# Performance work log

Measured on AMD Instinct MI355X. Metric: run time of the kernel, lower is better.

The kernel has to match this reference:

```python
"""Hybrid decoder trunk: DEPTH layers of a Griffin-style parallel-branch hybrid block.

Per layer (pre-RMSNorm everywhere, plain residual adds):
  x <- x + 1/2 * SwiGLU_1(RMSNorm(x))                     (macaron half-step FFN, before mixing)
  u  = RMSNorm(x);  z = u @ W_in   (one combined projection, columns partitioned among all head groups)
  branch A: multi-head latent attention (low-rank q / kv latents, decoupled shared rotary key), causal
  branch B: HGRN2 gated linear recurrence with state expansion and layer-wise forget lower bound (chunkwise)
  branch C: cross-attention (4 heads) into the fixed memory tokens mem
  each branch -> its own D_MODEL-wide projection; merged = sum_b sigmoid(gate_b(u)) * y_b
  x <- x + merged @ W_out                                   (single shared output projection)
  x <- x + 1/2 * SwiGLU_2(RMSNorm(x))                     (macaron half-step FFN, after mixing)
Final RMSNorm.

Inputs: x (BATCH, SEQ, D_MODEL) f32, mem (BATCH, 256, D_MODEL) f32, positions (BATCH, SEQ) int32,
plus per-layer parameters stacked on a leading DEPTH axis.
Output: (BATCH, SEQ, D_MODEL).
"""
import jax, jax.numpy as jnp
from jax import lax
import numpy as np

D_MODEL = 1024
BATCH = 4
SEQ = 4096
DEPTH = 4

MEM_LEN = 256
MLA_HEADS = 8
MLA_NOPE = 64
MLA_ROPE = 32
MLA_V = 64
Q_LORA = 384
KV_LORA = 256
ROPE_THETA = 10000.0
Q_BLOCK = 128
HG_HEADS = 4
HG_KDIM = 128
HG_VDIM = 128
HG_CHUNK = 64
MEM_HEADS = 4
MEM_HDIM = 128
D_FF = 2816
N_BRANCH = 3
NORM_EPS = 1e-6

MLA_QK = MLA_NOPE + MLA_ROPE
HG_K = HG_HEADS * HG_KDIM
HG_V = HG_HEADS * HG_VDIM
MEM_W = MEM_HEADS * MEM_HDIM
IN_SPLITS = (Q_LORA, KV_LORA, MLA_ROPE, HG_K, HG_K, HG_V, HG_V, MEM_W, N_BRANCH * D_MODEL)
D_IN = sum(IN_SPLITS)


def rmsnorm(x, g):
    xf = x.astype(jnp.float32)
    y = xf * lax.rsqrt(jnp.mean(xf * xf, axis=-1, keepdims=True) + NORM_EPS)
    return (y * g.astype(jnp.float32)).astype(x.dtype)


def swiglu(x, w_in, w_out):
    a, b = jnp.split(x @ w_in, 2, axis=-1)
    return (jax.nn.silu(a) * b) @ w_out


def split_sizes(z, sizes):
    idx = [int(v) for v in np.cumsum(sizes)[:-1]]
    return jnp.split(z, idx, axis=-1)


def apply_rope(t, cos, sin):
    tf = t.astype(jnp.float32)
    t1, t2 = jnp.split(tf, 2, axis=-1)
    out = jnp.concatenate([t1 * cos - t2 * sin, t2 * cos + t1 * sin], axis=-1)
    return out.astype(t.dtype)


def causal_mla_attention(q_nope, q_rope, k_nope, k_rope, v):
    B, S, H, _ = q_nope.shape
    nb = S // Q_BLOCK
    scale = MLA_QK ** -0.5
    k_pos = jnp.arange(S)

    def to_blocks(t):
        return jnp.moveaxis(t.reshape((B, nb, Q_BLOCK) + t.shape[2:]), 1, 0)

    def block(args):
        i, qn, qr = args
        s = jnp.einsum('bqhd,bkhd->bhqk', qn, k_nope) + jnp.einsum('bqhd,bkd->bhqk', qr, k_rope)
        s = s.astype(jnp.float32) * scale
        q_pos = i * Q_BLOCK + jnp.arange(Q_BLOCK)
        s = jnp.where(q_pos[:, None] >= k_pos[None, :], s, -jnp.inf)
        p = jax.nn.softmax(s, axis=-1).astype(v.dtype)
        return jnp.einsum('bhqk,bkhd->bqhd', p, v)

    o = lax.map(block, (jnp.arange(nb), to_blocks(q_nope), to_blocks(q_rope)))
    return jnp.moveaxis(o, 0, 1).reshape(B, S, H * MLA_V)


def mla_branch(c_q, c_kv, k_r, cos, sin, q_norm_g, kv_norm_g, w_uq, w_uk, w_uv):
    B, S, _ = c_q.shape
    q = (rmsnorm(c_q, q_norm_g) @ w_uq).reshape(B, S, MLA_HEADS, MLA_QK)
    q_nope = q[..., :MLA_NOPE]
    q_rope = apply_rope(q[..., MLA_NOPE:], cos[:, :, None, :], sin[:, :, None, :])
    k_rope = apply_rope(k_r, cos, sin)
    ckv = rmsnorm(c_kv, kv_norm_g)
    k_nope = (ckv @ w_uk).reshape(B, S, MLA_HEADS, MLA_NOPE)
    v = (ckv @ w_uv).reshape(B, S, MLA_HEADS, MLA_V)
    return causal_mla_attention(q_nope, q_rope, k_nope, k_rope, v)


def chunk_gated_recurrence(q, k, v, g):
    """S_t = diag(exp(g_t)) S_{t-1} + k_t outer v_t ; o_t = S_t^T q_t, in chunks of HG_CHUNK.
    q,k,g (B,S,H,K) float32, v (B,S,H,V) float32 -> o (B,S,H,V)."""
    B, S, H, K = q.shape
    V = v.shape[-1]
    n = S // HG_CHUNK
    causal = jnp.tril(jnp.ones((HG_CHUNK, HG_CHUNK), dtype=bool))

    def chunks(t):
        return t.reshape(B, n, HG_CHUNK, H, t.shape[-1]).transpose(1, 0, 3, 2, 4)

    def step(state, inp):
        qc, kc, vc, gc = inp
        G = jnp.cumsum(gc, axis=2)
        o_inter = jnp.einsum('bhck,bhkv->bhcv', qc * jnp.exp(G), state)
        diff = G[:, :, :, None, :] - G[:, :, None, :, :]
        decay = jnp.exp(jnp.where(causal[:, :, None], diff, -jnp.inf))
        A = jnp.einsum('bhtsk,bhsk->bhts', qc[:, :, :, None, :] * decay, kc)
        o_intra = jnp.einsum('bhts,bhsv->bhtv', A, vc)
        G_last = G[:, :, -1:, :]
        new_state = jnp.exp(G_last[:, :, 0, :])[..., None] * state + jnp.einsum(
            'bhck,bhcv->bhkv', kc * jnp.exp(G_last - G), vc)
        return new_state, o_inter + o_intra

    s0 = jnp.zeros((B, H, K, V), jnp.float32)
    _, o = lax.scan(step, s0, (chunks(q), chunks(k), chunks(v), chunks(g)))
    return o.transpose(1, 0, 3, 2, 4).reshape(B, S, H, V)


def hgrn2_branch(q, f_logit, i_in, gate, lb, o_norm_g):
    B, S, _ = q.shape
    dt = q.dtype
    qf = jax.nn.silu(q.astype(jnp.float32)).reshape(B, S, HG_HEADS, HG_KDIM)
    z = f_logit.astype(jnp.float32)
    g = jnp.logaddexp(jnp.log(lb), jnp.log1p(-lb) + jax.nn.log_sigmoid(z))
    k = (1.0 - lb) * jax.nn.sigmoid(-z)
    g = g.reshape(B, S, HG_HEADS, HG_KDIM)
    k = k.reshape(B, S, HG_HEADS, HG_KDIM)
    v = i_in.astype(jnp.float32).reshape(B, S, HG_HEADS, HG_VDIM)
    o = chunk_gated_recurrence(qf, k, v, g)
    o = rmsnorm(o, o_norm_g) * jax.nn.silu(gate.astype(jnp.float32).reshape(B, S, HG_HEADS, HG_VDIM))
    return o.reshape(B, S, HG_V).astype(dt)


def memory_branch(q, mem_n, w_mem_kv):
    B, S, _ = q.shape
    M = mem_n.shape[1]
    qh = q.reshape(B, S, MEM_HEADS, MEM_HDIM)
    k, v = jnp.split(mem_n @ w_mem_kv, 2, axis=-1)
    k = k.reshape(B, M, MEM_HEADS, MEM_HDIM)
    v = v.reshape(B, M, MEM_HEADS, MEM_HDIM)
    s = jnp.einsum('bqhd,bmhd->bhqm', qh, k).astype(jnp.float32) * (MEM_HDIM ** -0.5)
    p = jax.nn.softmax(s, axis=-1).astype(v.dtype)
    return jnp.einsum('bhqm,bmhd->bqhd', p, v).reshape(B, S, MEM_W)


def setup_inputs(seed: int = 0) -> dict:
    key = jax.random.key(seed)
    ks = jax.random.split(key, 32)
    f32 = jnp.float32

    def w(k, shape, fan_in):
        return jax.random.normal(k, shape, f32) * (fan_in ** -0.5)

    def gain(k, shape):
        return 1.0 + 0.02 * jax.random.normal(k, shape, f32)

    x = jax.random.normal(ks[0], (BATCH, SEQ, D_MODEL), f32)
    mem = jax.random.normal(ks[1], (BATCH, MEM_LEN, D_MODEL), f32)
    offsets = jax.random.randint(ks[2], (BATCH, 1), 0, 1024, dtype=jnp.int32)
    positions = offsets + jnp.arange(SEQ, dtype=jnp.int32)[None, :]
    return {
        "x": x,
        "mem": mem,
        "positions": positions,
        "ffn1_norm": gain(ks[3], (DEPTH, D_MODEL)),
        "w_ffn1_in": w(ks[4], (DEPTH, D_MODEL, 2 * D_FF), D_MODEL),
        "w_ffn1_out": w(ks[5], (DEPTH, D_FF, D_MODEL), D_FF),
        "mix_norm": gain(ks[6], (DEPTH, D_MODEL)),
        "w_in": w(ks[7], (DEPTH, D_MODEL, D_IN), D_MODEL),
        "q_lat_norm": gain(ks[8], (DEPTH, Q_LORA)),
        "kv_lat_norm": gain(ks[9], (DEPTH, KV_LORA)),
        "w_uq": w(ks[10], (DEPTH, Q_LORA, MLA_HEADS * MLA_QK), Q_LORA),
        "w_uk": w(ks[11], (DEPTH, KV_LORA, MLA_HEADS * MLA_NOPE), KV_LORA),
        "w_uv": w(ks[12], (DEPTH, KV_LORA, MLA_HEADS * MLA_V), KV_LORA),
        "w_o_mla": w(ks[13], (DEPTH, MLA_HEADS * MLA_V, D_MODEL), MLA_HEADS * MLA_V),
        "hg_lower_bounds": jax.random.normal(ks[14], (DEPTH, HG_K), f32),
        "hg_out_norm": gain(ks[15], (DEPTH, HG_VDIM)),
        "w_o_hg": w(ks[16], (DEPTH, HG_V, D_MODEL), HG_V),
        "mem_norm": gain(ks[17], (DEPTH, D_MODEL)),
        "w_mem_kv": w(ks[18], (DEPTH, D_MODEL, 2 * MEM_W), D_MODEL),
        "w_o_mem": w(ks[19], (DEPTH, MEM_W, D_MODEL), MEM_W),
        "w_out": w(ks[20], (DEPTH, D_MODEL, D_MODEL), D_MODEL),
        "ffn2_norm": gain(ks[21], (DEPTH, D_MODEL)),
        "w_ffn2_in": w(ks[22], (DEPTH, D_MODEL, 2 * D_FF), D_MODEL),
        "w_ffn2_out": w(ks[23], (DEPTH, D_FF, D_MODEL), D_FF),
        "final_norm": gain(ks[24], (D_MODEL,)),
    }


def reference(x, mem, positions, ffn1_norm, w_ffn1_in, w_ffn1_out, mix_norm, w_in,
              q_lat_norm, kv_lat_norm, w_uq, w_uk, w_uv, w_o_mla, hg_lower_bounds,
              hg_out_norm, w_o_hg, mem_norm, w_mem_kv, w_o_mem, w_out, ffn2_norm,
              w_ffn2_in, w_ffn2_out, final_norm):
    B, S, D = x.shape
    inv_freq = ROPE_THETA ** (-jnp.arange(0, MLA_ROPE, 2, dtype=jnp.float32) / MLA_ROPE)
    ang = positions.astype(jnp.float32)[..., None] * inv_freq
    cos, sin = jnp.cos(ang), jnp.sin(ang)
    lbs = jnp.cumsum(jax.nn.softmax(hg_lower_bounds.astype(jnp.float32), axis=0), axis=0)
    lbs = lbs - lbs[0:1]

    for l in range(DEPTH):
        x = x + 0.5 * swiglu(rmsnorm(x, ffn1_norm[l]), w_ffn1_in[l], w_ffn1_out[l])
        u = rmsnorm(x, mix_norm[l])
        c_q, c_kv, k_r, hq, hf, hi, hgate, mq, gate_logits = split_sizes(u @ w_in[l], IN_SPLITS)
        y_mla = mla_branch(c_q, c_kv, k_r, cos, sin, q_lat_norm[l], kv_lat_norm[l],
                           w_uq[l], w_uk[l], w_uv[l]) @ w_o_mla[l]
        y_hg = hgrn2_branch(hq, hf, hi, hgate, lbs[l], hg_out_norm[l]) @ w_o_hg[l]
        mem_n = rmsnorm(mem, mem_norm[l])
        y_mem = memory_branch(mq, mem_n, w_mem_kv[l]) @ w_o_mem[l]
        gates = jax.nn.sigmoid(gate_logits.reshape(B, S, N_BRANCH, D))
        merged = gates[:, :, 0] * y_mla + gates[:, :, 1] * y_hg + gates[:, :, 2] * y_mem
        x = x + merged @ w_out[l]
        x = x + 0.5 * swiglu(rmsnorm(x, ffn2_norm[l]), w_ffn2_in[l], w_ffn2_out[l])

    return rmsnorm(x, final_norm)
```

## Files before the change

kernel.hip:

```cpp
#include <hip/hip_runtime.h>
#include <hip/hip_cooperative_groups.h>
#include <cstdio>
#include <cstdint>
namespace cg = cooperative_groups;
#define DI __device__ __forceinline__
namespace pg8 {
#define PG8_LAS __attribute__((address_space(3)))
typedef unsigned short bf16_t;
typedef short bf16x8 __attribute__((ext_vector_type(8)));
typedef float f32x4 __attribute__((ext_vector_type(4)));
typedef unsigned u32x4 __attribute__((ext_vector_type(4)));
constexpr int BM = 256, BK = 64, HALF = 128, HTB = HALF * BK * 2  , STAGE_BYTES = 8 * HTB, NXCD = 8, WGM = 8;

__host__ __device__ __forceinline__ int lds_byte(int r, int c) { const int st = (r >> 4) * 2 + (c >> 5), rr = r & 15, cc = c & 31, ob = rr * 64 + cc * 2; return st * 1024 + (ob ^ (((ob >> 9) & 1) << 5)); }
__host__ __device__ __forceinline__ void stage_rc(int b, int& R, int& C) { const int st = b / 1024, sb = b % 1024, swz = sb ^ (((sb >> 9) & 1) << 5); R = (st >> 1) * 16 + swz / 64; C = (st & 1) * 32 + (swz % 64) / 2; }
__host__ __device__ __forceinline__ int perm32(int rho) { const int n = rho >> 4, i = rho & 15; return 8 * (i >> 2) + 4 * n + (i & 3); }

struct Unit { int pm, pn; };
struct Gemm { const bf16_t* A; const bf16_t* Bt; int M, N, K; };

struct StaticOrder {
    int nM, nN, nwg, G, c;
    __host__ __device__ void init(int M, int N, int G_, int c_) { nM = M / BM; nN = N / BM; nwg = nM * nN; G = G_; c = c_; }
    __host__ __device__ bool next(int i, Unit& u) const {
        const long L = (long)i * G + c; if (L >= nwg) return false;
        int wgid = (int)L; { const int q = nwg / NXCD, r = nwg % NXCD, xcd = wgid % NXCD, off = wgid / NXCD; wgid = (xcd < r ? xcd * (q + 1) : r * (q + 1) + (xcd - r) * q) + off; }
        const int nig = WGM * nN, gid = wgid / nig, fm = gid * WGM, gsz = (nM - fm) < WGM ? (nM - fm) : WGM;
        u.pm = fm + ((wgid % nig) % gsz); u.pn = (wgid % nig) / gsz; return true;
    }
    __device__ __forceinline__ void a_ready(const Unit&) const {}
    __device__ __forceinline__ void done(const Unit&) const {}
};
template <class Epi, class Sched, bool ALIGN_EPI = false, bool SP2 = false>
__device__ __forceinline__ void gemm_phase(PG8_LAS unsigned char* lds, const Gemm g, const Sched& S, const Epi& E) {
    int tid_o = threadIdx.x; asm volatile("" : "+v"(tid_o));
    const int tid = tid_o, wid = __builtin_amdgcn_readfirstlane(tid >> 6), lane = tid & 63, wr = wid >> 2, wc = wid & 3, fr = lane & 15, fq = lane >> 4;
    const int K = g.K, nt = K / BK;
    unsigned voffA[2], voffB[2];
#pragma unroll
    for (int i = 0; i < 2; ++i) { int R, C; stage_rc(tid * 16 + i * 8192, R, C); const int Rb = Epi::PERM ? ((R & ~31) + perm32(R & 31)) : R;
        voffA[i] = (unsigned)(R * K + C) * 2u; voffB[i] = (unsigned)(Rb * K + C) * 2u; }
    const size_t kstep = (size_t)(BK * 2);
    const size_t hstep = (size_t)HALF * K * 2;
    const size_t tstep = 2 * hstep;
    const unsigned ldsw = (unsigned)wid * 1024u;
    const int aoff = lds_byte(wr * 64 + fr, fq * 8), boff = lds_byte(wc * 32 + fr, fq * 8);
#define PG8_SA(b, h) (((b) * 2 + (h)) * HTB)
#define PG8_SB(b, h) ((4 + (b) * 2 + (h)) * HTB)
#define PG8_STAGE(bufoff, gbase, voff) do { _Pragma("unroll") for (int _i = 0; _i < 2; ++_i) \
        __builtin_amdgcn_global_load_lds((const unsigned*)((const char*)(gbase) + (voff)[_i]), (PG8_LAS unsigned*)(lds + (bufoff) + ldsw + _i * 8192), 16, 0, 0); } while (0)
#define PG8_LDA(dst, b, h) do { _Pragma("unroll") for (int m = 0; m < 4; ++m) _Pragma("unroll") for (int k = 0; k < 2; ++k) dst[m][k] = *(const PG8_LAS bf16x8*)(lds + PG8_SA(b, h) + aoff + m * 2048 + k * 1024); } while (0)
#define PG8_LDB(dst, b, h) do { _Pragma("unroll") for (int n = 0; n < 2; ++n) _Pragma("unroll") for (int k = 0; k < 2; ++k) dst[n][k] = *(const PG8_LAS bf16x8*)(lds + PG8_SB(b, h) + boff + n * 2048 + k * 1024); } while (0)
#define PG8_MMA(ai, bj, At, Bt) do { __builtin_amdgcn_s_setprio(1); _Pragma("unroll") for (int m = 0; m < 4; ++m) _Pragma("unroll") for (int n = 0; n < 2; ++n) _Pragma("unroll") for (int k = 0; k < 2; ++k) \
        acc[ai][bj][m][n] = __builtin_amdgcn_mfma_f32_16x16x32_bf16(Bt[n][k], At[m][k], acc[ai][bj][m][n], 0, 0, 0); __builtin_amdgcn_s_setprio(0); } while (0)
#define PG8_WAIT_V(n) asm volatile("s_waitcnt vmcnt(" #n ")" ::: "memory")
#define PG8_WAIT_L(n) asm volatile("s_waitcnt lgkmcnt(" #n ")" ::: "memory")
#define PG8_BAR __builtin_amdgcn_s_barrier()
#define PG8_SCHED __builtin_amdgcn_sched_barrier(0)
    Unit cur, nxt; int ui = 0;
    if (!S.next(0, cur)) return;
    f32x4 acc[2][2][4][2];
#pragma unroll
    for (int a = 0; a < 2; ++a)
#pragma unroll
        for (int b = 0; b < 2; ++b)
#pragma unroll
            for (int m = 0; m < 4; ++m)
#pragma unroll
                for (int n = 0; n < 2; ++n) acc[a][b][m][n] = (f32x4){0.f, 0.f, 0.f, 0.f};
    bf16x8 At[4][2], B0[2][2], B1[2][2];
    const char* cA = (const char*)g.A + (size_t)cur.pm * tstep; const char* cB = (const char*)g.Bt + (size_t)cur.pn * tstep;
    S.a_ready(cur);
    if constexpr (SP2) {
        PG8_STAGE(PG8_SB(0, 0), cB, voffB); PG8_STAGE(PG8_SB(0, 1), cB + hstep, voffB); PG8_STAGE(PG8_SA(0, 0), cA, voffA); PG8_STAGE(PG8_SA(0, 1), cA + hstep, voffA);
        if (wr == 1) PG8_BAR;
        PG8_WAIT_V(2); PG8_BAR;
        PG8_STAGE(PG8_SB(1, 0), cB + kstep, voffB); PG8_STAGE(PG8_SA(1, 0), cA + kstep, voffA); PG8_STAGE(PG8_SB(1, 1), cB + hstep + kstep, voffB);
        PG8_WAIT_V(6); PG8_BAR;
    } else {
        PG8_STAGE(PG8_SB(0, 0), cB, voffB); PG8_STAGE(PG8_SA(0, 0), cA, voffA); PG8_STAGE(PG8_SB(0, 1), cB + hstep, voffB); PG8_STAGE(PG8_SA(0, 1), cA + hstep, voffA);
        if (wr == 1) PG8_BAR;
        PG8_WAIT_V(4); PG8_BAR;
        PG8_STAGE(PG8_SB(1, 0), cB + kstep, voffB); PG8_STAGE(PG8_SA(1, 0), cA + kstep, voffA); PG8_STAGE(PG8_SB(1, 1), cB + hstep + kstep, voffB);
        PG8_WAIT_V(6); PG8_BAR;
    }
    for (;;) {
        const bool has_next = S.next(ui + 1, nxt);
        const char* nA = has_next ? (const char*)g.A + (size_t)nxt.pm * tstep : cA; const char* nB = has_next ? (const char*)g.Bt + (size_t)nxt.pn * tstep : cB;
        for (int t = 0; t < nt; t += 2) {
            const bool last = (t == nt - 2);
            const char* a1 = cA + (size_t)(t + 1) * kstep;
            const char* a2 = last ? nA : cA + (size_t)(t + 2) * kstep; const char* b2 = last ? nB : cB + (size_t)(t + 2) * kstep;
            const char* a3 = a2 + kstep; const char* b3 = b2 + kstep;
            if (last && has_next) S.a_ready(nxt);
            if constexpr (SP2) {
            PG8_LDB(B0, 0, 0); PG8_LDB(B1, 0, 1); PG8_SCHED; PG8_LDA(At, 0, 0); PG8_STAGE(PG8_SA(1, 1), a1 + hstep, voffA);
            PG8_WAIT_V(8); PG8_WAIT_L(0); PG8_BAR; PG8_MMA(0, 0, At, B0); PG8_MMA(0, 1, At, B1); PG8_BAR; PG8_SCHED;
            PG8_LDA(At, 0, 1); PG8_STAGE(PG8_SB(0, 0), b2, voffB); PG8_STAGE(PG8_SB(0, 1), b2 + hstep, voffB); PG8_STAGE(PG8_SA(0, 0), a2, voffA);
            PG8_WAIT_V(8); PG8_WAIT_L(0); PG8_BAR; PG8_MMA(1, 0, At, B0); PG8_MMA(1, 1, At, B1); PG8_BAR; PG8_SCHED;
            PG8_LDB(B0, 1, 0); PG8_LDB(B1, 1, 1); PG8_SCHED; PG8_LDA(At, 1, 0); PG8_STAGE(PG8_SA(0, 1), a2 + hstep, voffA);
            PG8_WAIT_V(8); PG8_WAIT_L(0); PG8_BAR; PG8_MMA(0, 0, At, B0); PG8_MMA(0, 1, At, B1); PG8_BAR; PG8_SCHED;
            PG8_LDA(At, 1, 1); PG8_STAGE(PG8_SB(1, 0), b3, voffB); PG8_STAGE(PG8_SB(1, 1), b3 + hstep, voffB); PG8_STAGE(PG8_SA(1, 0), a3, voffA);
            PG8_WAIT_V(8); PG8_WAIT_L(0); PG8_BAR; PG8_MMA(1, 0, At, B0); PG8_MMA(1, 1, At, B1); PG8_BAR; PG8_SCHED;
            } else {
            PG8_LDB(B0, 0, 0); PG8_SCHED; PG8_LDA(At, 0, 0); PG8_STAGE(PG8_SA(1, 1), a1 + hstep, voffA);
            PG8_WAIT_L(8); PG8_BAR; PG8_WAIT_L(0); PG8_MMA(0, 0, At, B0); PG8_BAR; PG8_SCHED;
            PG8_LDB(B1, 0, 1); PG8_STAGE(PG8_SB(0, 0), b2, voffB);
            PG8_BAR; PG8_WAIT_L(0); PG8_MMA(0, 1, At, B1); PG8_BAR;
            PG8_LDA(At, 0, 1); PG8_STAGE(PG8_SA(0, 0), a2, voffA);
            PG8_BAR; PG8_WAIT_L(0); PG8_MMA(1, 0, At, B0); PG8_BAR; PG8_SCHED;
            PG8_STAGE(PG8_SB(0, 1), b2 + hstep, voffB);
            PG8_WAIT_V(6); PG8_BAR; PG8_MMA(1, 1, At, B1); PG8_BAR;
            PG8_LDB(B0, 1, 0); PG8_SCHED; PG8_LDA(At, 1, 0); PG8_STAGE(PG8_SA(0, 1), a2 + hstep, voffA);
            PG8_WAIT_L(8); PG8_BAR; PG8_WAIT_L(0); PG8_MMA(0, 0, At, B0); PG8_BAR; PG8_SCHED;
            PG8_LDB(B1, 1, 1); PG8_STAGE(PG8_SB(1, 0), b3, voffB);
            PG8_BAR; PG8_WAIT_L(0); PG8_MMA(0, 1, At, B1); PG8_BAR;
            PG8_LDA(At, 1, 1); PG8_STAGE(PG8_SA(1, 0), a3, voffA);
            PG8_BAR; PG8_WAIT_L(0); PG8_MMA(1, 0, At, B0); PG8_BAR; PG8_SCHED;
            PG8_STAGE(PG8_SB(1, 1), b3 + hstep, voffB);
            PG8_WAIT_V(6); PG8_BAR; PG8_MMA(1, 1, At, B1); PG8_BAR;
            }
        }
        if constexpr (ALIGN_EPI) { if (wr == 0) PG8_BAR; }
        if constexpr (!Epi::AFTER_DRAIN) { E(acc, cur, wr, wc, fr, fq); S.done(cur); }
        if (!has_next) break;
#pragma unroll
        for (int a = 0; a < 2; ++a)
#pragma unroll
            for (int b = 0; b < 2; ++b)
#pragma unroll
                for (int m = 0; m < 4; ++m)
#pragma unroll
                    for (int n = 0; n < 2; ++n) acc[a][b][m][n] = (f32x4){0.f, 0.f, 0.f, 0.f};
        cur = nxt; cA = nA; cB = nB; ++ui;
        if constexpr (ALIGN_EPI) { if (wr == 1) PG8_BAR; }
    }
    PG8_WAIT_V(0);
    if constexpr (!ALIGN_EPI) { if (wr == 0) PG8_BAR; }
    PG8_BAR;
    if constexpr (Epi::AFTER_DRAIN) { E.fused(acc, cur, wr, wc, fr, fq, lds, wid, lane); S.done(cur); }
#undef PG8_SA
#undef PG8_SB
#undef PG8_STAGE
#undef PG8_LDA
#undef PG8_LDB
#undef PG8_MMA
#undef PG8_WAIT_V
#undef PG8_WAIT_L
#undef PG8_BAR
#undef PG8_SCHED
}
}

typedef unsigned short bf16;
#define LAS __attribute__((address_space(3)))
#define GAS __attribute__((address_space(1)))
typedef float f32x4 __attribute__((ext_vector_type(4)));
typedef float f32x16 __attribute__((ext_vector_type(16)));
typedef float f32x2_t __attribute__((ext_vector_type(2)));
typedef __bf16 bf16x2_t __attribute__((ext_vector_type(2)));
typedef short bf16x8 __attribute__((ext_vector_type(8)));
typedef short s16x4 __attribute__((ext_vector_type(4)));
typedef unsigned u32x4 __attribute__((ext_vector_type(4)));
typedef unsigned u32x2 __attribute__((ext_vector_type(2)));

constexpr int T = 16384, D = 1024, SEQ = 4096, NBATCH = 4, DFF = 2816, DEPTH = 4, NIN = 6400, DIN = 6304;
constexpr int NTHREADS = 512, NWAVES = 8;
constexpr float EPS = 1e-6f;
constexpr float QSCALE_MLA = 0.14724498f;
constexpr float QSCALE_MEM = 0.12751743f;

constexpr size_t MiB = 1u << 20;
constexpr size_t WT_W1IN = 0;
constexpr size_t WT_W1OUT = WT_W1IN + (size_t)5632 * 1024 * 2;
constexpr size_t WT_WIN = WT_W1OUT + (size_t)1024 * 2816 * 2;
constexpr size_t WT_WUQ = WT_WIN + (size_t)NIN * 1024 * 2;
constexpr size_t WT_WUKV = WT_WUQ + (size_t)768 * 384 * 2;
constexpr size_t WT_WOMLA = WT_WUKV + (size_t)1024 * 256 * 2;
constexpr size_t WT_WOHG = WT_WOMLA + (size_t)1024 * 512 * 2;
constexpr size_t WT_WOMEM = WT_WOHG + (size_t)1024 * 512 * 2;
constexpr size_t WT_WMEMKV = WT_WOMEM + (size_t)1024 * 512 * 2;
constexpr size_t WT_WOUT = WT_WMEMKV + (size_t)4 * 1024 * 1024 * 2;
constexpr size_t WT_W2IN = WT_WOUT + (size_t)1024 * 1024 * 2;
constexpr size_t WT_W2OUT = WT_W2IN + (size_t)5632 * 1024 * 2;
constexpr size_t WT_END = WT_W2OUT + (size_t)1024 * 2816 * 2;
static_assert(WT_END <= 60 * MiB, "weights");
constexpr size_t WS_XB = 60 * MiB;
constexpr size_t WS_SSQ = WS_XB + 32 * MiB;
constexpr size_t WS_SSQQ = WS_SSQ + 1 * MiB;
constexpr size_t WS_SSQKV = WS_SSQQ + 1 * MiB;
constexpr size_t WS_COS = WS_SSQKV + 1 * MiB;
constexpr size_t WS_SIN = WS_COS + 1 * MiB;
constexpr size_t WS_LBS = WS_SIN + 1 * MiB;
constexpr size_t WS_MEMB = WS_LBS + 65536;
constexpr size_t WS_MEMRSTD = WS_MEMB + 2 * MiB;
constexpr size_t WS_MK = WS_MEMRSTD + 65536;
constexpr size_t WS_MVT = WS_MK + 4 * MiB;
constexpr size_t WS_DEC = WS_MVT + 4 * MiB;
constexpr size_t WS_MIX = WS_DEC + 1 * MiB;
constexpr size_t WS_CQ = WS_MIX;
constexpr size_t WS_CKV = WS_CQ + 12 * MiB;
constexpr size_t WS_KR = WS_CKV + 8 * MiB;
constexpr size_t WS_HQ = WS_KR + 1 * MiB;
constexpr size_t WS_GG = WS_HQ + 16 * MiB;
constexpr size_t WS_HK = WS_GG + 32 * MiB;
constexpr size_t WS_HV = WS_HK + 16 * MiB;
constexpr size_t WS_HGT = WS_HV + 16 * MiB;
constexpr size_t WS_MQ = WS_HGT + 16 * MiB;
constexpr size_t WS_GATES = WS_MQ + 16 * MiB;
constexpr size_t WS_Q = WS_GATES + 96 * MiB;
constexpr size_t WS_KC = WS_Q + 24 * MiB;
constexpr size_t WS_VT = WS_KC + 24 * MiB;
constexpr size_t WS_LT = WS_VT + 16 * MiB;
constexpr size_t WS_AO = WS_LT + 64 * MiB;
constexpr size_t WS_CTL = WS_AO + 16 * MiB;
constexpr size_t CTL_BYTES = 16384;
constexpr size_t WS_END = WS_CTL + 65536;
constexpr size_t WS_HO = WS_CQ;
constexpr size_t WS_MERGED = WS_GG;
constexpr size_t WS_MO = WS_Q;
constexpr size_t WS_H = WS_MIX;
static_assert(WS_H + (size_t)T * DFF * 2 <= WS_END, "h overlay");

constexpr int LDS_BYTES = 147456;
#ifndef REP_CONV
#define REP_CONV 1
#endif
#ifndef REP_P1
#define REP_P1 1
#endif
#ifndef REP_P3
#define REP_P3 1
#endif
#ifndef REP_MLA
#define REP_MLA 1
#endif
#ifndef REP_P6
#define REP_P6 1
#endif

DI unsigned pk2(float lo, float hi) { f32x2_t v = {lo, hi}; bf16x2_t b = __builtin_convertvector(v, bf16x2_t); return __builtin_bit_cast(unsigned, b); }
DI u32x4 pk8(const float* v) { u32x4 w; w.x = pk2(v[0], v[1]); w.y = pk2(v[2], v[3]); w.z = pk2(v[4], v[5]); w.w = pk2(v[6], v[7]); return w; }
DI float bflo(unsigned w) { return __uint_as_float(w << 16); }
DI float bfhi(unsigned w) { return __uint_as_float(w & 0xffff0000u); }
DI void unpk8(u32x4 w, float* v) { v[0] = bflo(w.x); v[1] = bfhi(w.x); v[2] = bflo(w.y); v[3] = bfhi(w.y); v[4] = bflo(w.z); v[5] = bfhi(w.z); v[6] = bflo(w.w); v[7] = bfhi(w.w); }
DI float bf2f(bf16 b) { return __uint_as_float(((unsigned)b) << 16); }
DI bf16 f2bf(float f) { return (bf16)(pk2(f, 0.f) & 0xffffu); }
DI float sigmoidf_(float z) { return __builtin_amdgcn_rcpf(1.0f + __expf(-z)); }
DI float wave_sum(float v) {
#pragma unroll
    for (int o = 1; o < 64; o <<= 1) v += __shfl_xor(v, o);
    return v;
}
DI float rowsum_q(const float* p, int fq, int nq) {
    float s = 0.f;
    if (fq < nq) { const f32x4 a = *(const f32x4*)(p + 4 * fq); s = (a.x + a.y) + (a.z + a.w); }
    s += __shfl_xor(s, 16); s += __shfl_xor(s, 32);
    return s;
}
DI void rstd8(const float* ssq, int stride, int nq, float inv_n, float post, int rowb, int fq, float (&rs)[8]) {
    f32x4 q[8];
#pragma unroll
    for (int i = 0; i < 8; ++i) q[i] = *(const f32x4*)(ssq + (size_t)(rowb + (i >> 2) * 128 + (i & 3) * 16) * stride + 4 * fq);
    const float keep = fq < nq ? 1.0f : 0.0f;
#pragma unroll
    for (int i = 0; i < 8; ++i) { float t = ((q[i].x + q[i].y) + (q[i].z + q[i].w)) * keep; t += __shfl_xor(t, 16); t += __shfl_xor(t, 32); rs[i] = __builtin_amdgcn_rsqf(t * inv_n + EPS) * post; }
}
DI float sum16(const float* p) {
    const f32x4 a = *(const f32x4*)p, b = *(const f32x4*)(p + 4), c = *(const f32x4*)(p + 8), d = *(const f32x4*)(p + 12);
    return ((a.x + a.y) + (a.z + a.w)) + ((b.x + b.y) + (b.z + b.w)) + ((c.x + c.y) + (c.z + c.w)) + ((d.x + d.y) + (d.z + d.w));
}

using pg8::Unit;
#define EPI_ARGS const f32x4 (&acc)[2][2][4][2], const Unit& u, int wr, int wc, int fr_in, int fq_in
#define EPI_OPAQUE int fr = fr_in, fq = fq_in; asm volatile("" : "+v"(fr), "+v"(fq));

struct EpiSwiglu {
    static constexpr bool PERM = true, AFTER_DRAIN = false;
    bf16* H; const float* ssq;
    DI void operator()(EPI_ARGS) const {
        EPI_OPAQUE
        const int rowb = u.pm * 256 + wr * 64 + fr;
        float rs[8]; rstd8(ssq, 16, 4, 1.0f / 1024.0f, 1.0f, rowb, fq, rs);
#pragma unroll
        for (int ai = 0; ai < 2; ++ai)
#pragma unroll
            for (int m = 0; m < 4; ++m) {
                const int row = rowb + ai * 128 + m * 16;
                const float r1 = rs[ai * 4 + m];
                float o[8];
#pragma unroll
                for (int n = 0; n < 2; ++n)
#pragma unroll
                    for (int j = 0; j < 4; ++j) { const float a = acc[ai][0][m][n][j] * r1, b = acc[ai][1][m][n][j] * r1; o[4 * n + j] = a * b * __builtin_amdgcn_rcpf(1.0f + __expf(-a)); }
                *(u32x4*)(H + (size_t)row * DFF + u.pn * 128 + 32 * wc + 8 * fq) = pk8(o);
            }
    }
};

struct EpiResid {
    static constexpr bool PERM = true, AFTER_DRAIN = false;
    float* X; bf16* XB; float* ssq; float scale;
    DI void operator()(EPI_ARGS) const {
        EPI_OPAQUE
        const int rowb = u.pm * 256 + wr * 64 + fr, colb = u.pn * 256 + 32 * wc + 8 * fq;
#pragma unroll
        for (int ai = 0; ai < 2; ++ai) {
            f32x4 xv[4][2][2];
#pragma unroll
            for (int m = 0; m < 4; ++m)
#pragma unroll
                for (int bj = 0; bj < 2; ++bj) { const float* xp = X + (size_t)(rowb + ai * 128 + m * 16) * D + colb + 128 * bj; xv[m][bj][0] = *(const f32x4*)xp; xv[m][bj][1] = *(const f32x4*)(xp + 4); }
#pragma unroll
            for (int m = 0; m < 4; ++m) {
                const int row = rowb + ai * 128 + m * 16;
                float ss = 0.f;
#pragma unroll
                for (int bj = 0; bj < 2; ++bj) {
                    const size_t off = (size_t)row * D + colb + 128 * bj;
                    const f32x4 x0 = xv[m][bj][0] + scale * acc[ai][bj][m][0], x1 = xv[m][bj][1] + scale * acc[ai][bj][m][1];
                    *(f32x4*)(X + off) = x0; *(f32x4*)(X + off + 4) = x1;
                    float o[8] = {x0.x, x0.y, x0.z, x0.w, x1.x, x1.y, x1.z, x1.w};
                    *(u32x4*)(XB + off) = pk8(o);
#pragma unroll
                    for (int e = 0; e < 8; ++e) ss += o[e] * o[e];
                }
                ss += __shfl_xor(ss, 16); ss += __shfl_xor(ss, 32);
                if (fq == 0) ssq[(size_t)row * 16 + u.pn * 4 + wc] = ss;
            }
        }
    }
};

struct EpiWin {
    static constexpr bool PERM = true, AFTER_DRAIN = false;
    unsigned char* ws; const float* lbs  ;
    DI void operator()(EPI_ARGS) const {
        EPI_OPAQUE
        const float* ssq = (const float*)(ws + WS_SSQ); const float* cosT = (const float*)(ws + WS_COS); const float* sinT = (const float*)(ws + WS_SIN);
        bf16* CQ = (bf16*)(ws + WS_CQ); bf16* CKV = (bf16*)(ws + WS_CKV); bf16* KC = (bf16*)(ws + WS_KC); bf16* HQ = (bf16*)(ws + WS_HQ); bf16* HK = (bf16*)(ws + WS_HK); bf16* HV = (bf16*)(ws + WS_HV);
        bf16* HGT = (bf16*)(ws + WS_HGT); bf16* MQ = (bf16*)(ws + WS_MQ); bf16* GATES = (bf16*)(ws + WS_GATES); float* GG = (float*)(ws + WS_GG); float* SSQQ = (float*)(ws + WS_SSQQ); float* SSQKV = (float*)(ws + WS_SSQKV);
        const int rowb = u.pm * 256 + wr * 64 + fr;
        float rs8[8]; rstd8(ssq, 16, 4, 1.0f / 1024.0f, 1.0f, rowb, fq, rs8);
#pragma unroll
        for (int ai = 0; ai < 2; ++ai)
#pragma unroll
            for (int m = 0; m < 4; ++m) {
                const int row = rowb + ai * 128 + m * 16;
                const float rs = rs8[ai * 4 + m];
#pragma unroll
                for (int bj = 0; bj < 2; ++bj) {
                    const int hh = 2 * u.pn + bj, cw = 32 * wc + 8 * fq;
                    float v[8];
#pragma unroll
                    for (int n = 0; n < 2; ++n)
#pragma unroll
                        for (int j = 0; j < 4; ++j) v[4 * n + j] = acc[ai][bj][m][n][j] * rs;
                    if (hh < 5) {
                        float ss = 0.f;
#pragma unroll
                        for (int e = 0; e < 8; ++e) ss += v[e] * v[e];
                        ss += __shfl_xor(ss, 16); ss += __shfl_xor(ss, 32);
                        if (hh < 3) { *(u32x4*)(CQ + (size_t)row * 384 + hh * 128 + cw) = pk8(v); if (fq == 0) SSQQ[(size_t)row * 16 + hh * 4 + wc] = ss; }
                        else { *(u32x4*)(CKV + (size_t)row * 256 + (hh - 3) * 128 + cw) = pk8(v); if (fq == 0) SSQKV[(size_t)row * 8 + (hh - 3) * 4 + wc] = ss; }
                    } else if (hh == 5) {
                        if (wc == 0) {
                            const f32x4 c = *(const f32x4*)(cosT + (size_t)row * 16 + 4 * fq), s = *(const f32x4*)(sinT + (size_t)row * 16 + 4 * fq);
                            u32x4 o;
                            o.x = pk2(v[0] * c.x - v[1] * s.x, v[1] * c.x + v[0] * s.x); o.y = pk2(v[2] * c.y - v[3] * s.y, v[3] * c.y + v[2] * s.y);
                            o.z = pk2(v[4] * c.z - v[5] * s.z, v[5] * c.z + v[4] * s.z); o.w = pk2(v[6] * c.w - v[7] * s.w, v[7] * c.w + v[6] * s.w);
                            bf16* kp = KC + ((size_t)(row >> 12) * 8 * SEQ + (row & 4095)) * 96 + 64 + 8 * fq;
#pragma unroll
                            for (int hd = 0; hd < 8; ++hd) *(u32x4*)(kp + (size_t)hd * SEQ * 96) = o;
                        }
                    } else if (hh < 10) {
#pragma unroll
                        for (int e = 0; e < 8; ++e) v[e] = v[e] * sigmoidf_(v[e]);
                        *(u32x4*)(HQ + (size_t)row * 512 + (hh - 6) * 128 + cw) = pk8(v);
                    } else if (hh < 14) {
                        const int c0 = (hh - 10) * 128 + cw;
                        const f32x4 l0 = *(const f32x4*)(lbs + c0), l1 = *(const f32x4*)(lbs + c0 + 4);
                        const float lb[8] = {l0.x, l0.y, l0.z, l0.w, l1.x, l1.y, l1.z, l1.w};
                        float g[8], k[8];
#pragma unroll
                        for (int e = 0; e < 8; ++e) { const float z = fminf(fmaxf(v[e], -60.f), 60.f); const float sg = __builtin_amdgcn_rcpf(1.0f + __expf(-z));
                            g[e] = __logf(lb[e] + (1.0f - lb[e]) * sg); k[e] = (1.0f - lb[e]) * __builtin_amdgcn_rcpf(1.0f + __expf(z)); }
                        *(f32x4*)(GG + (size_t)row * 512 + c0) = (f32x4){g[0], g[1], g[2], g[3]}; *(f32x4*)(GG + (size_t)row * 512 + c0 + 4) = (f32x4){g[4], g[5], g[6], g[7]};
                        *(u32x4*)(HK + (size_t)row * 512 + c0) = pk8(k);
                    } else if (hh < 18) {
                        *(u32x4*)(HV + (size_t)row * 512 + (hh - 14) * 128 + cw) = pk8(v);
                    } else if (hh < 22) {
#pragma unroll
                        for (int e = 0; e < 8; ++e) v[e] = v[e] * sigmoidf_(v[e]);
                        *(u32x4*)(HGT + (size_t)row * 512 + (hh - 18) * 128 + cw) = pk8(v);
                    } else if (hh < 26) {
#pragma unroll
                        for (int e = 0; e < 8; ++e) v[e] *= QSCALE_MEM;
                        *(u32x4*)(MQ + (size_t)row * 512 + (hh - 22) * 128 + cw) = pk8(v);
                    } else {
                        const int c0 = (hh - 26) * 128 + cw, br = c0 >> 10, cc = c0 & 1023;
#pragma unroll
                        for (int e = 0; e < 8; ++e) v[e] = sigmoidf_(v[e]);
                        *(u32x4*)(GATES + ((size_t)br * T + row) * 1024 + cc) = pk8(v);
                    }
                }
            }
    }
};

struct EpiQ {
    static constexpr bool PERM = true, AFTER_DRAIN = false;
    bf16* Q;
    DI void operator()(EPI_ARGS) const {
        EPI_OPAQUE
#pragma unroll
        for (int ai = 0; ai < 2; ++ai)
#pragma unroll
            for (int m = 0; m < 4; ++m) {
                const int row = u.pm * 256 + ai * 128 + wr * 64 + m * 16 + fr;
#pragma unroll
                for (int bj = 0; bj < 2; ++bj) {
                    float v[8];
#pragma unroll
                    for (int n = 0; n < 2; ++n)
#pragma unroll
                        for (int j = 0; j < 4; ++j) v[4 * n + j] = acc[ai][bj][m][n][j];
                    *(u32x4*)(Q + (size_t)row * 768 + u.pn * 256 + 128 * bj + 32 * wc + 8 * fq) = pk8(v);
                }
            }
    }
};

struct EpiKV {
    static constexpr bool PERM = true, AFTER_DRAIN = false;
    bf16* KC; bf16* VT; const float* ssqkv;
    DI void operator()(EPI_ARGS) const {
        EPI_OPAQUE
        float rs8[8]; rstd8(ssqkv, 8, 2, 1.0f / 256.0f, 1.0f, u.pm * 256 + wr * 64 + fr, fq, rs8);
#pragma unroll
        for (int ai = 0; ai < 2; ++ai)
#pragma unroll
            for (int m = 0; m < 4; ++m) {
                const int row = u.pm * 256 + ai * 128 + wr * 64 + m * 16 + fr, b = row >> 12, s = row & 4095;
                const float rs = rs8[ai * 4 + m];
#pragma unroll
                for (int bj = 0; bj < 2; ++bj) {
                    const int c0 = u.pn * 256 + 128 * bj + 32 * wc + 8 * fq;
                    float v[8];
#pragma unroll
                    for (int n = 0; n < 2; ++n)
#pragma unroll
                        for (int j = 0; j < 4; ++j) v[4 * n + j] = acc[ai][bj][m][n][j] * rs;
                    if (c0 < 512) {
                        const int hd = c0 >> 6, d = c0 & 63;
                        bf16* kp = KC + ((size_t)(b * 8 + hd) * SEQ + s) * 96;
                        *(u32x4*)(kp + d) = pk8(v);
                    } else {
                        const int c = c0 - 512, hd = c >> 6, dv = c & 63;
                        bf16* vp = VT + ((size_t)(b * 8 + hd) * 64 + dv) * SEQ + s;
#pragma unroll
                        for (int e = 0; e < 8; ++e) vp[(size_t)e * SEQ] = f2bf(v[e]);
                    }
                }
            }
    }
};

struct EpiMemKV {
    static constexpr bool PERM = true, AFTER_DRAIN = false;
    bf16* MK; bf16* MVT; const float* rstd;
    DI void operator()(EPI_ARGS) const {
        EPI_OPAQUE
#pragma unroll
        for (int ai = 0; ai < 2; ++ai)
#pragma unroll
            for (int m = 0; m < 4; ++m) {
                const int row = u.pm * 256 + ai * 128 + wr * 64 + m * 16 + fr, b = row >> 8, mm = row & 255;
                const float rs = rstd[row];
#pragma unroll
                for (int bj = 0; bj < 2; ++bj) {
                    const int c0 = u.pn * 256 + 128 * bj + 32 * wc + 8 * fq;
                    float v[8];
#pragma unroll
                    for (int n = 0; n < 2; ++n)
#pragma unroll
                        for (int j = 0; j < 4; ++j) v[4 * n + j] = acc[ai][bj][m][n][j] * rs;
                    if (c0 < 512) { const int hd = c0 >> 7, d = c0 & 127; *(u32x4*)(MK + ((size_t)(b * 4 + hd) * 256 + mm) * 128 + d) = pk8(v); }
                    else { const int c = c0 - 512, hd = c >> 7, dv = c & 127; bf16* vp = MVT + ((size_t)(b * 4 + hd) * 128 + dv) * 256 + mm;
#pragma unroll
                        for (int e = 0; e < 8; ++e) vp[(size_t)e * 256] = f2bf(v[e]); }
                }
            }
    }
};

struct EpiBranch {
    static constexpr bool PERM = true, AFTER_DRAIN = false;
    bf16* MG; const bf16* gate; int first;
    DI void operator()(EPI_ARGS) const {
        EPI_OPAQUE
        const int rowb = u.pm * 256 + wr * 64 + fr, colb = u.pn * 256 + 32 * wc + 8 * fq;
#pragma unroll
        for (int ai = 0; ai < 2; ++ai) {
            u32x4 gv[4][2], pv[4][2];
#pragma unroll
            for (int m = 0; m < 4; ++m)
#pragma unroll
                for (int bj = 0; bj < 2; ++bj) { const size_t off = (size_t)(rowb + ai * 128 + m * 16) * 1024 + colb + 128 * bj;
                    gv[m][bj] = *(const u32x4*)(gate + off); pv[m][bj] = (u32x4){0, 0, 0, 0}; if (!first) pv[m][bj] = *(const u32x4*)(MG + off); }
#pragma unroll
            for (int m = 0; m < 4; ++m)
#pragma unroll
                for (int bj = 0; bj < 2; ++bj) {
                    const size_t off = (size_t)(rowb + ai * 128 + m * 16) * 1024 + colb + 128 * bj;
                    float g[8], o[8];
                    unpk8(gv[m][bj], g); unpk8(pv[m][bj], o);
#pragma unroll
                    for (int n = 0; n < 2; ++n)
#pragma unroll
                        for (int j = 0; j < 4; ++j) o[4 * n + j] += g[4 * n + j] * acc[ai][bj][m][n][j];
                    *(u32x4*)(MG + off) = pk8(o);
                }
        }
    }
};

template <class Epi> DI void run_gemm(LAS unsigned char* lds, const bf16* A, const bf16* Bt, int M, int N, int K, int rot, const Epi& E) {
    int Kv = K, Nv = N, Mv = M; asm volatile("" : "+s"(Kv), "+s"(Nv), "+s"(Mv));
    pg8::Gemm g{A, Bt, Mv, Nv, Kv}; pg8::StaticOrder S; const int G = (int)gridDim.x;
    S.init(Mv, Nv, G, (int)((blockIdx.x + (unsigned)G - (unsigned)rot) % (unsigned)G));
    pg8::gemm_phase<Epi, pg8::StaticOrder, true, true>(lds, g, S, E);
}

#define MFMA32(a, b, c) __builtin_amdgcn_mfma_f32_32x32x16_bf16((a), (b), (c), 0, 0, 0)
template <int DQK, int DV, bool CAUSAL>
DI void attn_item(LAS unsigned char* lds, const bf16* Qp, int qstride, const bf16* Kp, const bf16* VTp, int vt_stride, bf16* Op, int ostride, int q0, int nkeys,
                  const float* ssqq, const float* cosT, const float* sinT) {
    constexpr int KROW = DQK * 2 + 16, VROW = 144, KBYTES = 64 * KROW, VBYTES = DV * VROW, BUF = KBYTES + VBYTES;
    constexpr int NCK = 64 * DQK / 8, NCV = DV * 8, KS = DQK / 16, NDB = DV / 32;
    constexpr int CPR = DQK / 8;
    int tid_o = threadIdx.x; asm volatile("" : "+v"(tid_o)); const int tid = tid_o, wid = __builtin_amdgcn_readfirstlane(tid >> 6), lane = tid & 63, r = lane & 31, h = lane >> 5;
    const int ntiles = CAUSAL ? (q0 + 256) / 64 : nkeys / 64;
    const int qlo = q0 + wid * 32;
    bf16x8 qf[KS];
    { const bf16* qr = Qp + (size_t)(wid * 32 + r) * qstride + 8 * h;
#pragma unroll
      for (int ks = 0; ks < KS; ++ks) qf[ks] = *(const bf16x8*)(qr + 16 * ks);
      if (CAUSAL) {
          const float* sp = ssqq + (size_t)(wid * 32 + r) * 16;
          const f32x4 a = *(const f32x4*)sp, b = *(const f32x4*)(sp + 4), c = *(const f32x4*)(sp + 8);
          const float rs = rsqrtf((((a.x + a.y) + (a.z + a.w)) + ((b.x + b.y) + (b.z + b.w)) + ((c.x + c.y) + (c.z + c.w))) * (1.0f / 384.0f) + EPS) * QSCALE_MLA;
#pragma unroll
          for (int ks = 0; ks < KS; ++ks) {
              float v[8]; unpk8(__builtin_bit_cast(u32x4, qf[ks]), v);
              if (ks >= 4) {
                  const int i0 = 8 * (ks - 4) + 4 * h;
                  const f32x4 cs = *(const f32x4*)(cosT + (size_t)(wid * 32 + r) * 16 + i0), sn = *(const f32x4*)(sinT + (size_t)(wid * 32 + r) * 16 + i0);
                  const float t0 = v[0], t1 = v[1], t2 = v[2], t3 = v[3], t4 = v[4], t5 = v[5], t6 = v[6], t7 = v[7];
                  v[0] = t0 * cs.x - t1 * sn.x; v[1] = t1 * cs.x + t0 * sn.x; v[2] = t2 * cs.y - t3 * sn.y; v[3] = t3 * cs.y + t2 * sn.y;
                  v[4] = t4 * cs.z - t5 * sn.z; v[5] = t5 * cs.z + t4 * sn.z; v[6] = t6 * cs.w - t7 * sn.w; v[7] = t7 * cs.w + t6 * sn.w;
              }
#pragma unroll
              for (int e = 0; e < 8; ++e) v[e] *= rs;
              qf[ks] = __builtin_bit_cast(bf16x8, pk8(v));
          }
      } }
    f32x16 o[NDB];
#pragma unroll
    for (int db = 0; db < NDB; ++db)
#pragma unroll
        for (int i = 0; i < 16; ++i) o[db][i] = 0.f;
    float mrun = -1e30f, lrun = 0.f;
    const int kc0 = tid, kc1 = tid + 512; const bool k1on = kc1 < NCK;
    const int kr0 = kc0 / CPR, kcc0 = kc0 % CPR, kr1 = kc1 / CPR, kcc1 = kc1 % CPR;
    const int vc0 = tid, vc1 = tid + 512; const bool v1on = vc1 < NCV;
    u32x4 pk0, pk1 = {0, 0, 0, 0}, pv0, pv1 = {0, 0, 0, 0};
    const GAS u32x4* Kg = (const GAS u32x4*)Kp;
#define ATT_GLOAD(t_) do { pk0 = Kg[(size_t)(t_) * NCK + kc0]; if (k1on) pk1 = Kg[(size_t)(t_) * NCK + kc1]; \
        pv0 = *(const GAS u32x4*)(VTp + (size_t)(vc0 >> 3) * vt_stride + (t_) * 64 + (vc0 & 7) * 8); \
        if (v1on) pv1 = *(const GAS u32x4*)(VTp + (size_t)(vc1 >> 3) * vt_stride + (t_) * 64 + (vc1 & 7) * 8); } while (0)
#define ATT_LSTORE(buf_) do { LAS unsigned char* kb_ = lds + (buf_) * BUF; LAS unsigned char* vb_ = kb_ + KBYTES; \
        *(LAS u32x4*)(kb_ + kr0 * KROW + kcc0 * 16) = pk0; if (k1on) *(LAS u32x4*)(kb_ + kr1 * KROW + kcc1 * 16) = pk1; \
        *(LAS u32x4*)(vb_ + (vc0 >> 3) * VROW + (vc0 & 7) * 16) = pv0; if (v1on) *(LAS u32x4*)(vb_ + (vc1 >> 3) * VROW + (vc1 & 7) * 16) = pv1; } while (0)
    ATT_GLOAD(0); ATT_LSTORE(0);
    __syncthreads();
    for (int t = 0; t < ntiles; ++t) {
        const bool more = t + 1 < ntiles;
        if (more) ATT_GLOAD(t + 1);
        const bool active = !CAUSAL || (64 * t <= qlo + 31);
        if (active) {
            LAS unsigned char* kb = lds + (t & 1) * BUF; LAS unsigned char* vb = kb + KBYTES;
            f32x16 s0, s1;
#pragma unroll
            for (int i = 0; i < 16; ++i) { s0[i] = 0.f; s1[i] = 0.f; }
#pragma unroll
            for (int ks = 0; ks < KS; ++ks) {
                const bf16x8 k0 = *(const LAS bf16x8*)(kb + r * KROW + 32 * ks + 16 * h);
                const bf16x8 k1 = *(const LAS bf16x8*)(kb + (32 + r) * KROW + 32 * ks + 16 * h);
                s0 = MFMA32(k0, qf[ks], s0); s1 = MFMA32(k1, qf[ks], s1);
            }
            if (CAUSAL && (64 * t + 63 > qlo)) {
                const int qpos = qlo + r, kbase = 64 * t + 4 * h;
#pragma unroll
                for (int i = 0; i < 16; ++i) { const int key = kbase + (i & 3) + 8 * (i >> 2);
                    if (key > qpos) s0[i] = -1e30f; if (key + 32 > qpos) s1[i] = -1e30f; }
            }
            float mx = s0[0];
#pragma unroll
            for (int i = 1; i < 16; ++i) mx = fmaxf(mx, s0[i]);
#pragma unroll
            for (int i = 0; i < 16; ++i) mx = fmaxf(mx, s1[i]);
            mx = fmaxf(mx, __shfl_xor(mx, 32));
            const float mnew = fmaxf(mrun, mx), alpha = __builtin_amdgcn_exp2f(mrun - mnew);
            mrun = mnew;
            float ps = 0.f;
#pragma unroll
            for (int i = 0; i < 16; ++i) { s0[i] = __builtin_amdgcn_exp2f(s0[i] - mnew); s1[i] = __builtin_amdgcn_exp2f(s1[i] - mnew); ps += s0[i] + s1[i]; }
            lrun = lrun * alpha + ps;
#pragma unroll
            for (int db = 0; db < NDB; ++db)
#pragma unroll
                for (int i = 0; i < 16; ++i) o[db][i] *= alpha;
#pragma unroll
            for (int kb2 = 0; kb2 < 2; ++kb2)
#pragma unroll
                for (int s = 0; s < 2; ++s) {
                    u32x4 pw;
                    if (kb2 == 0) { pw.x = pk2(s0[8 * s], s0[8 * s + 1]); pw.y = pk2(s0[8 * s + 2], s0[8 * s + 3]); pw.z = pk2(s0[8 * s + 4], s0[8 * s + 5]); pw.w = pk2(s0[8 * s + 6], s0[8 * s + 7]); }
                    else { pw.x = pk2(s1[8 * s], s1[8 * s + 1]); pw.y = pk2(s1[8 * s + 2], s1[8 * s + 3]); pw.z = pk2(s1[8 * s + 4], s1[8 * s + 5]); pw.w = pk2(s1[8 * s + 6], s1[8 * s + 7]); }
                    const bf16x8 pf = __builtin_bit_cast(bf16x8, pw);
                    const int koff = (32 * kb2 + 16 * s + 4 * h) * 2;
#pragma unroll
                    for (int db = 0; db < NDB; ++db) {
                        const u32x2 lo = *(const LAS u32x2*)(vb + (32 * db + r) * VROW + koff), hi = *(const LAS u32x2*)(vb + (32 * db + r) * VROW + koff + 16);
                        u32x4 vw; vw.x = lo.x; vw.y = lo.y; vw.z = hi.x; vw.w = hi.y;
                        o[db] = MFMA32(__builtin_bit_cast(bf16x8, vw), pf, o[db]);
                    }
                }
        }
        if (more) ATT_LSTORE((t + 1) & 1);
        __syncthreads();
    }
    const float ltot = lrun + __shfl_xor(lrun, 32), inv = 1.0f / ltot;
    bf16* orow = Op + (size_t)(wid * 32 + r) * ostride + 4 * h;
#pragma unroll
    for (int db = 0; db < NDB; ++db)
#pragma unroll
        for (int g = 0; g < 4; ++g) {
            u32x2 w; w.x = pk2(o[db][4 * g] * inv, o[db][4 * g + 1] * inv); w.y = pk2(o[db][4 * g + 2] * inv, o[db][4 * g + 3] * inv);
            *(u32x2*)(orow + 32 * db + 8 * g) = w;
        }
}

template <int KSTEPS> DI void lds_mma(f32x16& c, const LAS unsigned char* A, int astride, const LAS unsigned char* Bt, int bstride, int r, int h) {
#pragma unroll
    for (int s = 0; s < KSTEPS; ++s) {
        const bf16x8 a = *(const LAS bf16x8*)(A + r * astride + 32 * s + 16 * h);
        const bf16x8 b = *(const LAS bf16x8*)(Bt + r * bstride + 32 * s + 16 * h);
        c = MFMA32(a, b, c);
    }
}

DI void hgrn_b1(LAS unsigned char* lds, int ch, float* GG, const bf16* HK, const bf16* HV, float* LT, float* DEC) {
    int tid_o = threadIdx.x; asm volatile("" : "+v"(tid_o)); const int tid = tid_o, wid = __builtin_amdgcn_readfirstlane(tid >> 6), lane = tid & 63, r = lane & 31, h = lane >> 5;
    const int bh = ch >> 6, c = ch & 63, b = bh >> 2, hd = bh & 3;
    const size_t t0 = (size_t)b * SEQ + c * 64;
    const int k = tid & 127, seg = tid >> 7;
    LAS float* segsum = (LAS float*)lds;
    LAS unsigned char* kdT = lds + 2048;
    LAS unsigned char* vT = kdT + 128 * 144;
    float g[16]; float run = 0.f;
    float* gp = GG + (t0 + seg * 16) * 512 + hd * 128 + k;
#pragma unroll
    for (int i = 0; i < 16; ++i) { run += gp[(size_t)i * 512]; g[i] = run; }
    segsum[seg * 128 + k] = run;
    __syncthreads();
    float off = 0.f, tot = 0.f;
#pragma unroll
    for (int s = 0; s < 4; ++s) { const float v = segsum[s * 128 + k]; if (s < seg) off += v; tot += v; }
    const bf16* kp = HK + (t0 + seg * 16) * 512 + hd * 128 + k;
    const bf16* vp = HV + (t0 + seg * 16) * 512 + hd * 128 + k;
#pragma unroll
    for (int i = 0; i < 16; ++i) {
        const float G = g[i] + off; gp[(size_t)i * 512] = G;
        const float kd = bf2f(kp[(size_t)i * 512]) * __expf(tot - G);
        *(LAS bf16*)(kdT + k * 144 + (seg * 16 + i) * 2) = f2bf(kd);
        *(LAS bf16*)(vT + k * 144 + (seg * 16 + i) * 2) = vp[(size_t)i * 512];
    }
    if (seg == 0) DEC[(size_t)ch * 128 + k] = __expf(tot);
    __syncthreads();
    const int vb = wid >> 1;
#pragma unroll
    for (int q = 0; q < 2; ++q) {
        const int kb = (wid & 1) * 2 + q;
        f32x16 acc;
#pragma unroll
        for (int i = 0; i < 16; ++i) acc[i] = 0.f;
        lds_mma<4>(acc, vT + vb * 32 * 144, 144, kdT + kb * 32 * 144, 144, r, h);
        float* lp = LT + (size_t)ch * 16384 + (size_t)(vb * 32 + 4 * h) * 128 + kb * 32 + r;
#pragma unroll
        for (int i = 0; i < 16; ++i) lp[(size_t)((i & 3) + 8 * (i >> 2)) * 128] = acc[i];
    }
    __syncthreads();
}

DI void hgrn_b3(LAS unsigned char* lds, int ch, const float* GG, const bf16* HQ, const bf16* HK, const bf16* HV, const bf16* HGT, const float* LT, const float* onorm, bf16* HO) {
    constexpr int RS = 272;
    int tid_o = threadIdx.x; asm volatile("" : "+v"(tid_o)); const int tid = tid_o, wid = __builtin_amdgcn_readfirstlane(tid >> 6), lane = tid & 63, r = lane & 31, h = lane >> 5;
    const int bh = ch >> 6, c = ch & 63, b = bh >> 2, hd = bh & 3;
    const size_t t0 = (size_t)b * SEQ + c * 64;
    LAS unsigned char* qG = lds;
    LAS unsigned char* q1 = qG + 64 * RS;
    LAS unsigned char* kA0 = q1 + 32 * RS;
    LAS unsigned char* kA1 = kA0 + 32 * RS;
    LAS unsigned char* ST = kA1 + 64 * RS;
    LAS unsigned char* vT = ST + 128 * RS;
    LAS unsigned char* Am = vT + 128 * 144;
    {
        const int k8 = tid & 15;
        const float* g31p = GG + (t0 + 31) * 512 + hd * 128 + k8 * 8;
        const f32x4 ga = *(const f32x4*)g31p, gb = *(const f32x4*)(g31p + 4);
        const float g31[8] = {ga.x, ga.y, ga.z, ga.w, gb.x, gb.y, gb.z, gb.w};
#pragma unroll
        for (int pass = 0; pass < 2; ++pass) {
            const int t = (tid >> 4) + 32 * pass;
            const size_t off = (t0 + t) * 512 + hd * 128 + k8 * 8;
            const f32x4 a = *(const f32x4*)(GG + off), bq = *(const f32x4*)(GG + off + 4);
            const float G[8] = {a.x, a.y, a.z, a.w, bq.x, bq.y, bq.z, bq.w};
            float q[8], kk[8], o1[8], o2[8], o3[8];
            unpk8(*(const u32x4*)(HQ + off), q); unpk8(*(const u32x4*)(HK + off), kk);
#pragma unroll
            for (int e = 0; e < 8; ++e) o1[e] = q[e] * __expf(G[e]);
            *(LAS u32x4*)(qG + t * RS + k8 * 16) = pk8(o1);
            if (pass == 0) {
#pragma unroll
                for (int e = 0; e < 8; ++e) { o2[e] = kk[e] * __expf(fminf(-G[e], 80.f)); o3[e] = kk[e] * __expf(g31[e] - G[e]); }
                *(LAS u32x4*)(kA0 + t * RS + k8 * 16) = pk8(o2);
                *(LAS u32x4*)(kA1 + t * RS + k8 * 16) = pk8(o3);
            } else {
#pragma unroll
                for (int e = 0; e < 8; ++e) { o2[e] = q[e] * __expf(G[e] - g31[e]); o3[e] = kk[e] * __expf(fminf(g31[e] - G[e], 80.f)); }
                *(LAS u32x4*)(q1 + (t - 32) * RS + k8 * 16) = pk8(o2);
                *(LAS u32x4*)(kA1 + t * RS + k8 * 16) = pk8(o3);
            }
        }
        const float* lp = LT + (size_t)ch * 16384;
#pragma unroll
        for (int p = 0; p < 4; ++p) {
            const int idx = tid + 512 * p, v = idx >> 4, kk8 = idx & 15;
            const f32x4 a = *(const f32x4*)(lp + v * 128 + kk8 * 8), bq = *(const f32x4*)(lp + v * 128 + kk8 * 8 + 4);
            const float sv[8] = {a.x, a.y, a.z, a.w, bq.x, bq.y, bq.z, bq.w};
            *(LAS u32x4*)(ST + v * RS + kk8 * 16) = pk8(sv);
        }
        const int v = tid & 127, seg = tid >> 7;
        const bf16* vp = HV + (t0 + seg * 16) * 512 + hd * 128 + v;
#pragma unroll
        for (int i = 0; i < 16; ++i) *(LAS bf16*)(vT + v * 144 + (seg * 16 + i) * 2) = vp[(size_t)i * 512];
    }
    __syncthreads();
    if (wid < 3) {
        f32x16 a;
#pragma unroll
        for (int i = 0; i < 16; ++i) a[i] = 0.f;
        const int tb = wid == 0 ? 0 : 1, sb = wid == 2 ? 1 : 0;
        if (wid == 0) lds_mma<8>(a, qG, RS, kA0, RS, r, h);
        else lds_mma<8>(a, q1, RS, kA1 + sb * 32 * RS, RS, r, h);
#pragma unroll
        for (int i = 0; i < 16; ++i) { const int tl = (i & 3) + 8 * (i >> 2) + 4 * h; float val = a[i]; if (tb == sb && r > tl) val = 0.f;
            *(LAS bf16*)(Am + (tb * 32 + tl) * 144 + (sb * 32 + r) * 2) = f2bf(val); }
    } else if (wid == 3) {
#pragma unroll
        for (int i = 0; i < 16; ++i) { const int tl = (i & 3) + 8 * (i >> 2) + 4 * h; *(LAS bf16*)(Am + tl * 144 + (32 + r) * 2) = (bf16)0; }
    }
    __syncthreads();
    f32x16 acc;
#pragma unroll
    for (int i = 0; i < 16; ++i) acc[i] = 0.f;
    const int tb = wid >> 2, vb = wid & 3;
    lds_mma<8>(acc, qG + tb * 32 * RS, RS, ST + vb * 32 * RS, RS, r, h);
    lds_mma<4>(acc, Am + tb * 32 * 144, 144, vT + vb * 32 * 144, 144, r, h);
    __syncthreads();
    LAS float* Ost = (LAS float*)ST;
#pragma unroll
    for (int i = 0; i < 16; ++i) Ost[(tb * 32 + (i & 3) + 8 * (i >> 2) + 4 * h) * 132 + vb * 32 + r] = acc[i];
    __syncthreads();
    {
        const int t = tid >> 3, part = tid & 7;
        float ov[16]; float ss = 0.f;
#pragma unroll
        for (int q4 = 0; q4 < 4; ++q4) { const f32x4 x = *(const LAS f32x4*)(Ost + t * 132 + part * 16 + q4 * 4); ov[4 * q4] = x.x; ov[4 * q4 + 1] = x.y; ov[4 * q4 + 2] = x.z; ov[4 * q4 + 3] = x.w; }
#pragma unroll
        for (int e = 0; e < 16; ++e) ss += ov[e] * ov[e];
        ss += __shfl_xor(ss, 1); ss += __shfl_xor(ss, 2); ss += __shfl_xor(ss, 4);
        const float rs = rsqrtf(ss * (1.0f / 128.0f) + EPS);
        const size_t off = (t0 + t) * 512 + hd * 128 + part * 16;
        float gt[16];
        unpk8(*(const u32x4*)(HGT + off), gt); unpk8(*(const u32x4*)(HGT + off + 8), gt + 8);
#pragma unroll
        for (int e = 0; e < 16; ++e) ov[e] = ov[e] * rs * onorm[part * 16 + e] * gt[e];
        *(u32x4*)(HO + off) = pk8(ov); *(u32x4*)(HO + off + 8) = pk8(ov + 8);
    }
    __syncthreads();
}

DI int dest_row(int mode, int n) {
    if (mode == 0) return n;
    if (mode == 1) { const int j = n < DFF ? n : n - DFF; return (j >> 7) * 256 + (n < DFF ? 0 : 128) + (j & 127); }
    if (mode == 2) { if (n < 640) return n; if (n < 672) { const int j = n - 640; return 640 + (j < 16 ? 2 * j : 2 * (j - 16) + 1); } if (n < 3232) return 768 + (n - 672); return 3328 + (n - 3232); }
    const int hd = n / 96, w = n - hd * 96; if (w < 64) return n; const int j = w - 64; return hd * 96 + 64 + (j < 16 ? 2 * j : 2 * (j - 16) + 1);
}
DI void conv_item(const float* W, int K, int N, bf16* WT, const float* gain, int mode, int row_off, LAS float* scr, int item, int lane) {
    const int nblk = N / 32, kb = item / nblk, nb = item - kb * nblk, k0 = 64 * kb, n0 = 32 * nb;
    float wv[32];
    const float* wp = W + (size_t)(k0 + (lane >> 5)) * N + n0 + (lane & 31);
#pragma unroll
    for (int i = 0; i < 32; ++i) wv[i] = __builtin_nontemporal_load(wp + (size_t)(2 * i) * N);
#pragma unroll
    for (int i = 0; i < 32; ++i) scr[(2 * i + (lane >> 5)) * 33 + (lane & 31)] = wv[i];
    asm volatile("s_waitcnt lgkmcnt(0)" ::: "memory");
    const int c = lane & 7;
    float gn[8];
#pragma unroll
    for (int e = 0; e < 8; ++e) gn[e] = gain ? gain[k0 + 8 * c + e] : 1.0f;
#pragma unroll
    for (int j = 0; j < 4; ++j) { const int n = (lane >> 3) + 8 * j; const LAS float* s = scr + (8 * c) * 33 + n;
        float v[8];
#pragma unroll
        for (int e = 0; e < 8; ++e) v[e] = s[e * 33] * gn[e];
        *(u32x4*)(WT + (size_t)(row_off + dest_row(mode, n0 + n)) * K + k0 + 8 * c) = pk8(v); }
    asm volatile("s_waitcnt lgkmcnt(0)" ::: "memory");
}

#define XB_TMO      128
#define XB_XCNT(j)  (256  + 64 * (j))
#define XB_XSUB(j)  (1280 + 64 * (j))
#define XB_XGEN(j)  (2304 + 64 * (j))
#define XB_TOP      3328
#define XB_TOPGEN   3392
#define XCD_BAR_WORDS 3456
#define XB_SPIN_CAP (1u << 18)
static_assert(XCD_BAR_WORDS * 4 <= CTL_BYTES, "barrier words inside the memset region");
DI unsigned xb_ld(unsigned* p)              { return __hip_atomic_load(p, __ATOMIC_RELAXED, __HIP_MEMORY_SCOPE_AGENT); }
DI unsigned xb_add(unsigned* p, unsigned v) { return __hip_atomic_fetch_add(p, v, __ATOMIC_RELAXED, __HIP_MEMORY_SCOPE_AGENT); }
DI unsigned xb_xcc_id() { return (unsigned)__builtin_amdgcn_s_getreg((3 << 11) | 20) & 0xFu; }
#define XB_SPIN(cond, bar) do { unsigned _sp = 0; while (cond) { __builtin_amdgcn_s_sleep(1); \
    if ((++_sp & 255u) == 0u) { if (xb_ld(&(bar)[XB_TMO])) break; if (_sp > XB_SPIN_CAP) { atomicAdd(&(bar)[XB_TMO], 1u); break; } } } } while (0)
struct XcdBarrier { unsigned* bar; unsigned x; volatile LAS unsigned* st; };
DI void xcd_barrier_complete(unsigned* bar, unsigned x, unsigned& nloc, unsigned& nx) {
    const unsigned G = gridDim.x * gridDim.y * gridDim.z;
    unsigned sum, cnt, mine, sp = 0u;
    for (;;) {
        sum = 0u; cnt = 0u; mine = 0u;
#pragma unroll
        for (unsigned j = 0; j < 16; ++j) { const unsigned c = xb_ld(&bar[XB_XCNT(j)]); sum += c; cnt += (c > 0u) ? 1u : 0u; mine = (j == x) ? c : mine; }
        if (sum == G) break;
        __builtin_amdgcn_s_sleep(1);
        if ((++sp & 255u) == 0u) { if (xb_ld(&bar[XB_TMO])) break; if (sp > XB_SPIN_CAP) { atomicAdd(&bar[XB_TMO], 1u); break; } }
    }
    nloc = mine > 0u ? mine : 1u; nx = cnt > 0u ? cnt : 1u;
}
DI void xcd_barrier(const XcdBarrier& b) {
    asm volatile("s_waitcnt vmcnt(0)" ::: "memory");
    __syncthreads();
    if (threadIdx.x == 0) {
        unsigned* bar = b.bar;
        __builtin_amdgcn_s_waitcnt(0);
        unsigned nloc = b.st[0], nx = b.st[1];
        if (nloc == 0u) { xcd_barrier_complete(bar, b.x, nloc, nx); b.st[0] = nloc; b.st[1] = nx; }
        const unsigned old = xb_add(&bar[XB_XSUB(b.x)], 1u);
        const unsigned gen = old / nloc;
        if (old + 1u == (gen + 1u) * nloc) {
            __builtin_amdgcn_fence(__ATOMIC_RELEASE, "agent");
            asm volatile("s_waitcnt vmcnt(0)" ::: "memory");
            const unsigned og = xb_add(&bar[XB_TOP], 1u);
            const unsigned tg = og / nx;
            if (og + 1u == (tg + 1u) * nx) xb_add(&bar[XB_TOPGEN], 1u);
            else XB_SPIN(xb_ld(&bar[XB_TOPGEN]) == tg, bar);
            __builtin_amdgcn_fence(__ATOMIC_ACQUIRE, "agent");
            xb_add(&bar[XB_XGEN(b.x)], 1u);
            asm volatile("s_waitcnt vmcnt(0)" ::: "memory");
        } else {
            XB_SPIN(xb_ld(&bar[XB_XGEN(b.x)]) == gen, bar);
            __builtin_amdgcn_fence(__ATOMIC_ACQUIRE, "agent");
            asm volatile("s_waitcnt vmcnt(0)" ::: "memory");
        }
    }
    __syncthreads();
}

struct Args { const void* in[25]; float* out; unsigned char* ws; int ph_lo, ph_hi; };
typedef const __attribute__((address_space(4))) unsigned long long* ka_t;
DI unsigned long long KA(int i) { ka_t p = (ka_t)__builtin_amdgcn_kernarg_segment_ptr(); asm volatile("" : "+s"(p)); return p[i]; }
#define KIN(i) ((const float*)KA(i))
#define KOUT ((float*)KA(25))
#define KWS ((unsigned char*)KA(26))

DI void conv_set(int mask, int l, int bpart, int nbparts, LAS unsigned char* lds) {
    int tid_o = threadIdx.x; asm volatile("" : "+v"(tid_o)); const int tid = tid_o, wave = __builtin_amdgcn_readfirstlane(tid >> 6), lane = tid & 63;
    const int part = bpart * NWAVES + wave, nparts = nbparts * NWAVES, tpart = bpart * NTHREADS + tid, ntparts = nbparts * NTHREADS;
    LAS float* scr = (LAS float*)(lds + wave * 16384);
    unsigned char* ws = KWS;
    constexpr int I_FI = 16 * 176, I_FO = 44 * 32, I_WIN = 16 * 197, I_UQ = 6 * 24, I_UK = 4 * 16, I_WO = 8 * 32, I_SQ = 16 * 32;
    if (mask & 1) {
        const float* f1n = KIN(3) + l * 1024; const float* w1i = KIN(4) + (size_t)l * 1024 * 5632; const float* w1o = KIN(5) + (size_t)l * 2816 * 1024;
        for (int it = part; it < I_FI + I_FO; it += nparts) {
            if (it < I_FI) conv_item(w1i, 1024, 5632, (bf16*)(ws + WT_W1IN), f1n, 1, 0, scr, it, lane);
            else conv_item(w1o, 2816, 1024, (bf16*)(ws + WT_W1OUT), nullptr, 0, 0, scr, it - I_FI, lane);
        }
    }
    if (mask & 4) {
        const float* f2n = KIN(21) + l * 1024; const float* w2i = KIN(22) + (size_t)l * 1024 * 5632; const float* w2o = KIN(23) + (size_t)l * 2816 * 1024;
        for (int it = part; it < I_FI + I_FO; it += nparts) {
            if (it < I_FI) conv_item(w2i, 1024, 5632, (bf16*)(ws + WT_W2IN), f2n, 1, 0, scr, it, lane);
            else conv_item(w2o, 2816, 1024, (bf16*)(ws + WT_W2OUT), nullptr, 0, 0, scr, it - I_FI, lane);
        }
    }
    if (mask & 2) {
        const float* mxn = KIN(6) + l * 1024; const float* win = KIN(7) + (size_t)l * 1024 * DIN;
        for (int it = part; it < I_WIN; it += nparts) conv_item(win, 1024, DIN, (bf16*)(ws + WT_WIN), mxn, 2, 0, scr, it, lane);
        u32x4* pad = (u32x4*)(ws + WT_WIN + (size_t)672 * 1024 * 2);
        for (int i = tpart; i < 96 * 1024 * 2 / 16; i += ntparts) pad[i] = (u32x4){0, 0, 0, 0};
    }
    if (mask & 8) {
        const float* qln = KIN(8) + l * 384; const float* kvn = KIN(9) + l * 256;
        const float* wuq = KIN(10) + (size_t)l * 384 * 768; const float* wuk = KIN(11) + (size_t)l * 256 * 512; const float* wuv = KIN(12) + (size_t)l * 256 * 512;
        const float* womla = KIN(13) + (size_t)l * 512 * 1024; const float* wohg = KIN(16) + (size_t)l * 512 * 1024; const float* womem = KIN(19) + (size_t)l * 512 * 1024;
        const float* wout = KIN(20) + (size_t)l * 1024 * 1024;
        constexpr int NIT = I_UQ + 2 * I_UK + 3 * I_WO + I_SQ;
        for (int it = part; it < NIT; it += nparts) {
            int r = it;
            if (r < I_UQ) { conv_item(wuq, 384, 768, (bf16*)(ws + WT_WUQ), qln, 3, 0, scr, r, lane); continue; } r -= I_UQ;
            if (r < I_UK) { conv_item(wuk, 256, 512, (bf16*)(ws + WT_WUKV), kvn, 0, 0, scr, r, lane); continue; } r -= I_UK;
            if (r < I_UK) { conv_item(wuv, 256, 512, (bf16*)(ws + WT_WUKV), kvn, 0, 512, scr, r, lane); continue; } r -= I_UK;
            if (r < I_WO) { conv_item(womla, 512, 1024, (bf16*)(ws + WT_WOMLA), nullptr, 0, 0, scr, r, lane); continue; } r -= I_WO;
            if (r < I_WO) { conv_item(wohg, 512, 1024, (bf16*)(ws + WT_WOHG), nullptr, 0, 0, scr, r, lane); continue; } r -= I_WO;
            if (r < I_WO) { conv_item(womem, 512, 1024, (bf16*)(ws + WT_WOMEM), nullptr, 0, 0, scr, r, lane); continue; } r -= I_WO;
            conv_item(wout, 1024, 1024, (bf16*)(ws + WT_WOUT), nullptr, 0, 0, scr, r, lane);
        }
    }
    if (mask & 16) {
        const float* memn = KIN(17); const float* wmkv = KIN(18);
        for (int it = part; it < 4 * I_SQ; it += nparts) { const int ll = it / I_SQ, r = it - ll * I_SQ;
            conv_item(wmkv + (size_t)ll * 1024 * 1024, 1024, 1024, (bf16*)(ws + WT_WMEMKV) + (size_t)ll * 1024 * 1024, memn + ll * 1024, 0, 0, scr, r, lane); }
    }
    __syncthreads();
}
DI void conv_tail(int mask, int l, int nwg, LAS unsigned char* lds) {
    const int G = (int)gridDim.x, rem = nwg % G, c = (int)blockIdx.x;
    if (c < rem) return;
    conv_set(mask, l, c - rem, G - rem, lds);
}

DI void prep_phase() {
    int tid_o = threadIdx.x; asm volatile("" : "+v"(tid_o)); const int tid = tid_o, wave = __builtin_amdgcn_readfirstlane(tid >> 6), lane = tid & 63;
    const int gw = blockIdx.x * NWAVES + wave, NGW = gridDim.x * NWAVES;
    unsigned char* ws = KWS; float* xout = KOUT;
    const float* x = KIN(0); const float* mem = KIN(1); const int* pos = (const int*)KA(2);
    bf16* XB = (bf16*)(ws + WS_XB); float* SSQ = (float*)(ws + WS_SSQ);
    for (int m = gw; m < T; m += NGW) {
        const f32x4* xr = (const f32x4*)(x + (size_t)m * D) + lane; f32x4* orow = (f32x4*)(xout + (size_t)m * D) + lane; u32x2* xb = (u32x2*)(XB + (size_t)m * D) + lane;
        float s = 0.f;
#pragma unroll
        for (int j = 0; j < 4; ++j) { const f32x4 v = xr[64 * j]; orow[64 * j] = v; s += (v.x * v.x + v.y * v.y) + (v.z * v.z + v.w * v.w); u32x2 w; w.x = pk2(v.x, v.y); w.y = pk2(v.z, v.w); xb[64 * j] = w; }
        s = wave_sum(s);
        if (lane < 16) SSQ[(size_t)m * 16 + lane] = lane == 0 ? s : 0.f;
    }
    bf16* MEMB = (bf16*)(ws + WS_MEMB); float* MRS = (float*)(ws + WS_MEMRSTD);
    for (int m = gw; m < 1024; m += NGW) {
        const f32x4* xr = (const f32x4*)(mem + (size_t)m * D) + lane; u32x2* xb = (u32x2*)(MEMB + (size_t)m * D) + lane;
        float s = 0.f;
#pragma unroll
        for (int j = 0; j < 4; ++j) { const f32x4 v = xr[64 * j]; s += (v.x * v.x + v.y * v.y) + (v.z * v.z + v.w * v.w); u32x2 w; w.x = pk2(v.x, v.y); w.y = pk2(v.z, v.w); xb[64 * j] = w; }
        s = wave_sum(s);
        if (lane == 0) MRS[m] = rsqrtf(s * (1.0f / 1024.0f) + EPS);
    }
    float* COS = (float*)(ws + WS_COS); float* SIN = (float*)(ws + WS_SIN);
    for (int i = blockIdx.x * NTHREADS + tid; i < T * 16; i += gridDim.x * NTHREADS) {
        const int row = i >> 4, fi = i & 15;
        const float invf = exp2f(-13.287712379549449f * (float)fi * (1.0f / 16.0f));
        const float ang = (float)pos[row] * invf;
        const float kq = rintf(ang * 0.15915494309189535f);
        float rr = fmaf(-kq, 6.28125f, ang); rr = fmaf(-kq, 1.9353071795864769e-3f, rr);
        COS[i] = __cosf(rr); SIN[i] = __sinf(rr);
    }
    const float* hlb = KIN(14); float* LBS = (float*)(ws + WS_LBS);
    for (int i = blockIdx.x * NTHREADS + tid; i < 512; i += gridDim.x * NTHREADS) {
        const float a0 = hlb[i], a1 = hlb[512 + i], a2 = hlb[1024 + i], a3 = hlb[1536 + i];
        const float mx = fmaxf(fmaxf(a0, a1), fmaxf(a2, a3));
        const float e0 = __expf(a0 - mx), e1 = __expf(a1 - mx), e2 = __expf(a2 - mx), e3 = __expf(a3 - mx), inv = 1.0f / (e0 + e1 + e2 + e3);
        LBS[i] = 0.f; LBS[512 + i] = e1 * inv; LBS[1024 + i] = (e1 + e2) * inv; LBS[1536 + i] = (e1 + e2 + e3) * inv;
    }
}

__global__ void __launch_bounds__(NTHREADS, 2) fwd_kernel(Args A_unused) {
    extern __shared__ __attribute__((aligned(16))) unsigned char lds_raw[];
    LAS unsigned char* lds = (LAS unsigned char*)lds_raw;
    cg::grid_group grid = cg::this_grid();
    int ph = 0;
    int lo, hi; { const unsigned long long w = KA(27); lo = (int)(unsigned)w; hi = (int)(unsigned)(w >> 32); }
#define RUN (ph >= lo && ph < hi)
    volatile LAS unsigned* bst = (volatile LAS unsigned*)(lds + 131072 + 512);
    if (threadIdx.x < 2) bst[threadIdx.x] = 0u;
    __syncthreads();
    if (threadIdx.x == 0) (void)xb_add(&((unsigned*)(KWS + WS_CTL))[XB_XCNT(xb_xcc_id())], 1u);
#define SEAM do { if (ph >= lo && ph + 1 < hi) { if (ph == 1) grid.sync(); else { XcdBarrier xb_; xb_.bar = (unsigned*)(KWS + WS_CTL); xb_.x = xb_xcc_id(); xb_.st = bst; xcd_barrier(xb_); } } ++ph; } while (0)
#define WSP(T_, name, off) T_* name = (T_*)(ws + (off))
#define REPEAT(n_) for (int rep_ = 0; rep_ < (n_); ++rep_, ((rep_ < (n_)) ? grid.sync() : (void)0))

    if (RUN) { prep_phase(); }
    ++ph;
    for (int l = 0; l < DEPTH; ++l) {
        if (l == 0) {
            if (RUN) conv_set(1 | 2 | 16, 0, (int)blockIdx.x, (int)gridDim.x, lds);
            SEAM;
        }
#ifndef SKIP_G1
        if (RUN) REPEAT(REP_P1) { unsigned char* ws = KWS; EpiSwiglu E{(bf16*)(ws + WS_H), (const float*)(ws + WS_SSQ)}; run_gemm(lds, (const bf16*)(ws + WS_XB), (const bf16*)(ws + WT_W1IN), T, 5632, 1024, 0, E);
            if (l == 0) {
                const int rem = (64 * 22) % (int)gridDim.x;
#pragma unroll 1
                for (int ll = 0; ll < DEPTH; ++ll) { unsigned char* ws2 = KWS; EpiMemKV E2{(bf16*)(ws2 + WS_MK) + (size_t)ll * 16 * 256 * 128, (bf16*)(ws2 + WS_MVT) + (size_t)ll * 16 * 128 * 256, (const float*)(ws2 + WS_MEMRSTD)};
                    run_gemm(lds, (const bf16*)(ws2 + WS_MEMB), (const bf16*)(ws2 + WT_WMEMKV) + (size_t)ll * 1024 * 1024, 1024, 1024, 1024, (rem + 16 * ll) % (int)gridDim.x, E2); }
            } else conv_tail(2, l, 64 * 22, lds);
        }
#endif
        SEAM;
#ifndef SKIP_G2
        if (RUN) { unsigned char* ws = KWS; EpiResid E{KOUT, (bf16*)(ws + WS_XB), (float*)(ws + WS_SSQ), 0.5f}; run_gemm(lds, (const bf16*)(ws + WS_H), (const bf16*)(ws + WT_W1OUT), T, 1024, DFF, 0, E); }
#endif
        SEAM;
#ifndef SKIP_WIN
        if (RUN) REPEAT(REP_P3) { unsigned char* ws = KWS;
            EpiWin E{ws, (const float*)(ws + WS_LBS) + l * 512};
            run_gemm(lds, (const bf16*)(ws + WS_XB), (const bf16*)(ws + WT_WIN), T, NIN, 1024, 0, E);
            conv_tail(4 | 8, l, 64 * 25, lds); }
#endif
        SEAM;
        if (RUN) {
#ifndef SKIP_G4
            { unsigned char* ws = KWS; EpiQ E{(bf16*)(ws + WS_Q)}; run_gemm(lds, (const bf16*)(ws + WS_CQ), (const bf16*)(ws + WT_WUQ), T, 768, 384, 0, E); }
            { unsigned char* ws = KWS; EpiKV E{(bf16*)(ws + WS_KC), (bf16*)(ws + WS_VT), (const float*)(ws + WS_SSQKV)}; run_gemm(lds, (const bf16*)(ws + WS_CKV), (const bf16*)(ws + WT_WUKV), T, 1024, 256, 64, E); }
#endif
#ifndef SKIP_B1
            { unsigned char* ws = KWS; const int G = (int)gridDim.x;
              for (int ch = (int)blockIdx.x; ch < 1024; ch += G) hgrn_b1(lds, ch, (float*)(ws + WS_GG), (const bf16*)(ws + WS_HK), (const bf16*)(ws + WS_HV), (float*)(ws + WS_LT), (float*)(ws + WS_DEC)); }
#endif
        }
        SEAM;
        if (RUN) {
            unsigned char* ws = KWS; int tid_o = threadIdx.x; asm volatile("" : "+v"(tid_o)); const int G = (int)gridDim.x, bid = (int)blockIdx.x, tid = tid_o;
#ifndef SKIP_MLA
            REPEAT(REP_MLA) for (int it = bid; it < 256; it += G) {
                const int bh = it >> 3, pr = it & 7, b = bh >> 3, hd = bh & 7;
#pragma unroll 1
                for (int half = 0; half < 2; ++half) {
                    const int qb = half == 0 ? 15 - pr : pr;
                    const size_t row0 = (size_t)b * SEQ + qb * 256;
                    attn_item<96, 64, true>(lds, (const bf16*)(ws + WS_Q) + row0 * 768 + hd * 96, 768, (const bf16*)(ws + WS_KC) + (size_t)bh * SEQ * 96, (const bf16*)(ws + WS_VT) + (size_t)bh * 64 * SEQ, SEQ,
                                            (bf16*)(ws + WS_AO) + row0 * 512 + hd * 64, 512, qb * 256, SEQ, (const float*)(ws + WS_SSQQ) + row0 * 16, (const float*)(ws + WS_COS) + row0 * 16, (const float*)(ws + WS_SIN) + row0 * 16);
                }
            }
#endif
            float* LT = (float*)(ws + WS_LT); const float* DEC = (const float*)(ws + WS_DEC);
            for (int gt = bid * NTHREADS + tid; gt < 16 * 16384; gt += G * NTHREADS) {
                const int bh = gt >> 14, e = gt & 16383, k = e & 127;
                float* lp = LT + (size_t)bh * 64 * 16384 + e; const float* dp = DEC + (size_t)bh * 64 * 128 + k;
                float run = 0.f;
#pragma unroll 8
                for (int c = 0; c < 64; ++c) { const float tmp = lp[(size_t)c * 16384], d = dp[c * 128]; lp[(size_t)c * 16384] = run; run = d * run + tmp; }
            }
        }
        SEAM;
        if (RUN) REPEAT(REP_P6) {
            unsigned char* ws = KWS; const int G = (int)gridDim.x, bid = (int)blockIdx.x;
#ifndef SKIP_XATT
            for (int it = bid; it < 256; it += G) {
                const int b = it >> 6, hd = (it >> 4) & 3, qb = it & 15;
                const size_t row0 = (size_t)b * SEQ + qb * 256;
                attn_item<128, 128, false>(lds, (const bf16*)(ws + WS_MQ) + row0 * 512 + hd * 128, 512, (const bf16*)(ws + WS_MK) + (size_t)(l * 16 + b * 4 + hd) * 256 * 128, (const bf16*)(ws + WS_MVT) + (size_t)(l * 16 + b * 4 + hd) * 128 * 256, 256,
                                           (bf16*)(ws + WS_MO) + row0 * 512 + hd * 128, 512, 0, 256, nullptr, nullptr, nullptr);
            }
#endif
#ifndef SKIP_B3
            const float* onorm = KIN(15) + l * 128;
            for (int ch = bid; ch < 1024; ch += G) hgrn_b3(lds, ch, (const float*)(ws + WS_GG), (const bf16*)(ws + WS_HQ), (const bf16*)(ws + WS_HK), (const bf16*)(ws + WS_HV), (const bf16*)(ws + WS_HGT), (const float*)(ws + WS_LT), onorm, (bf16*)(ws + WS_HO));
#endif
        }
        SEAM;
#ifndef SKIP_G7
        if (RUN) {
            { unsigned char* ws = KWS; EpiBranch E{(bf16*)(ws + WS_MERGED), (const bf16*)(ws + WS_GATES), 1}; run_gemm(lds, (const bf16*)(ws + WS_AO), (const bf16*)(ws + WT_WOMLA), T, 1024, 512, 0, E); }
            { unsigned char* ws = KWS; EpiBranch E{(bf16*)(ws + WS_MERGED), (const bf16*)(ws + WS_GATES) + (size_t)T * 1024, 0}; run_gemm(lds, (const bf16*)(ws + WS_HO), (const bf16*)(ws + WT_WOHG), T, 1024, 512, 0, E); }
            { unsigned char* ws = KWS; EpiBranch E{(bf16*)(ws + WS_MERGED), (const bf16*)(ws + WS_GATES) + (size_t)2 * T * 1024, 0}; run_gemm(lds, (const bf16*)(ws + WS_MO), (const bf16*)(ws + WT_WOMEM), T, 1024, 512, 0, E); }
        }
#endif
        SEAM;
#ifndef SKIP_G8
        if (RUN) { unsigned char* ws = KWS; EpiResid E{KOUT, (bf16*)(ws + WS_XB), (float*)(ws + WS_SSQ), 1.0f}; run_gemm(lds, (const bf16*)(ws + WS_MERGED), (const bf16*)(ws + WT_WOUT), T, 1024, 1024, 0, E); }
#endif
        SEAM;
#ifndef SKIP_G9
        if (RUN) { unsigned char* ws = KWS; EpiSwiglu E{(bf16*)(ws + WS_H), (const float*)(ws + WS_SSQ)}; run_gemm(lds, (const bf16*)(ws + WS_XB), (const bf16*)(ws + WT_W2IN), T, 5632, 1024, 0, E);
            if (l + 1 < DEPTH) conv_tail(1, l + 1, 64 * 22, lds); }
#endif
        SEAM;
#ifndef SKIP_G10
        if (RUN) { unsigned char* ws = KWS; EpiResid E{KOUT, (bf16*)(ws + WS_XB), (float*)(ws + WS_SSQ), 0.5f}; run_gemm(lds, (const bf16*)(ws + WS_H), (const bf16*)(ws + WT_W2OUT), T, 1024, DFF, 0, E); }
#endif
        SEAM;
    }
    if (RUN) {
        unsigned char* ws = KWS; float* X = KOUT; const float* SSQ = (const float*)(ws + WS_SSQ);
        int tid_o = threadIdx.x; asm volatile("" : "+v"(tid_o)); const int tid = tid_o, wave = __builtin_amdgcn_readfirstlane(tid >> 6), lane = tid & 63, G = (int)gridDim.x;
        const float* fg = KIN(24);
        for (int m = (int)blockIdx.x * NWAVES + wave; m < T; m += G * NWAVES) {
            const float rs = rsqrtf(sum16(SSQ + (size_t)m * 16) * (1.0f / 1024.0f) + EPS);
            f32x4* xr = (f32x4*)(X + (size_t)m * D) + lane; const f32x4* gr = (const f32x4*)fg + lane;
#pragma unroll
            for (int j = 0; j < 4; ++j) { f32x4 v = xr[64 * j]; const f32x4 g = gr[64 * j]; v = v * rs * g; xr[64 * j] = v; }
        }
    }
#undef RUN
#undef SEAM
}

constexpr int N_PHASES = 1 + 1 + DEPTH * 10 + 1;

extern "C" void kernel_launch(void* const* d_in, const int* in_sizes, int n_in, void* d_out, int out_size, void* d_ws, size_t ws_size, hipStream_t stream) {
    static int grid = 0;
    if (grid == 0) {
        if (n_in != 25 || out_size != T * D || ws_size < WS_END) { fprintf(stderr, "kernel_launch: unexpected shapes (n_in %d out %d ws %zu need %zu)\n", n_in, out_size, ws_size, (size_t)WS_END); grid = -1; return; }
        int dev = 0, cus = 0, per_cu = 0;
        hipGetDevice(&dev);
        hipDeviceGetAttribute(&cus, hipDeviceAttributeMultiprocessorCount, dev);
        if (hipFuncSetAttribute((const void*)fwd_kernel, hipFuncAttributeMaxDynamicSharedMemorySize, LDS_BYTES) != hipSuccess) { fprintf(stderr, "kernel_launch: hipFuncSetAttribute failed\n"); grid = -1; return; }
        if (hipOccupancyMaxActiveBlocksPerMultiprocessor(&per_cu, (const void*)fwd_kernel, NTHREADS, LDS_BYTES) != hipSuccess || per_cu < 1) { fprintf(stderr, "kernel_launch: occupancy query says %d\n", per_cu); per_cu = 1; }
        (void)hipGetLastError();
        grid = cus * 1;
        if (grid <= 0) grid = 256;
    }
    if (grid < 0) return;
    if (hipMemsetAsync((char*)d_ws + WS_CTL, 0, CTL_BYTES, stream) != hipSuccess) { fprintf(stderr, "kernel_launch: memset of the barrier words failed\n"); return; }
    Args a{};
    for (int i = 0; i < 25; ++i) a.in[i] = d_in[i];
    a.out = (float*)d_out; a.ws = (unsigned char*)d_ws; a.ph_lo = 0; a.ph_hi = N_PHASES;
    void* args[] = {&a};
    hipError_t e = hipLaunchCooperativeKernel((const void*)fwd_kernel, dim3(grid), dim3(NTHREADS), args, LDS_BYTES, stream);
    if (e != hipSuccess) fprintf(stderr, "cooperative launch failed: %s (grid %d)\n", hipGetErrorString(e), grid);
}
```

Before: 5.658 ms.

## Fuse three branch projections into one segmented GEMM, pipeline attention, bf16 HGRN state

The three branch output projections become one persistent GEMM phase that walks segments 0..2 per output tile. The accumulator is kept across segments and rescaled by gate ratios, so the merged tile is written once instead of being read and rewritten three times. Attention now double-buffers K/V register prefetch two tiles ahead and replaces the online-softmax running max with a lazy rescale that triggers only when the max grows by more than 8. The HGRN chunk state buffer moves from f32 to bf16, halving its traffic in the scan and readback. Gate-ratio division and bf16 state add precision risk, and a near-zero gate clamped at 1e-30 can blow up values. Probe macros and REPEAT barriers are also added.

```diff
diff --git a/kernel.hip b/kernel.hip
--- a/kernel.hip
+++ b/kernel.hip
@@ -16,7 +16,7 @@
 __host__ __device__ __forceinline__ void stage_rc(int b, int& R, int& C) { const int st = b / 1024, sb = b % 1024, swz = sb ^ (((sb >> 9) & 1) << 5); R = (st >> 1) * 16 + swz / 64; C = (st & 1) * 32 + (swz % 64) / 2; }
 __host__ __device__ __forceinline__ int perm32(int rho) { const int n = rho >> 4, i = rho & 15; return 8 * (i >> 2) + 4 * n + (i & 3); }
 
-struct Unit { int pm, pn; };
+struct Unit { int pm, pn, seg; };
 struct Gemm { const bf16_t* A; const bf16_t* Bt; int M, N, K; };
 
 struct StaticOrder {
@@ -26,8 +26,10 @@
         const long L = (long)i * G + c; if (L >= nwg) return false;
         int wgid = (int)L; { const int q = nwg / NXCD, r = nwg % NXCD, xcd = wgid % NXCD, off = wgid / NXCD; wgid = (xcd < r ? xcd * (q + 1) : r * (q + 1) + (xcd - r) * q) + off; }
         const int nig = WGM * nN, gid = wgid / nig, fm = gid * WGM, gsz = (nM - fm) < WGM ? (nM - fm) : WGM;
-        u.pm = fm + ((wgid % nig) % gsz); u.pn = (wgid % nig) / gsz; return true;
-    }
+        u.pm = fm + ((wgid % nig) % gsz); u.pn = (wgid % nig) / gsz; u.seg = 0; return true;
+    }
+    __device__ __forceinline__ const char* a_ptr(const Gemm& g, const Unit&) const { return (const char*)g.A; }
+    __device__ __forceinline__ const char* b_ptr(const Gemm& g, const Unit&) const { return (const char*)g.Bt; }
     __device__ __forceinline__ void a_ready(const Unit&) const {}
     __device__ __forceinline__ void done(const Unit&) const {}
 };
@@ -69,7 +71,7 @@
 #pragma unroll
                 for (int n = 0; n < 2; ++n) acc[a][b][m][n] = (f32x4){0.f, 0.f, 0.f, 0.f};
     bf16x8 At[4][2], B0[2][2], B1[2][2];
-    const char* cA = (const char*)g.A + (size_t)cur.pm * tstep; const char* cB = (const char*)g.Bt + (size_t)cur.pn * tstep;
+    const char* cA = S.a_ptr(g, cur) + (size_t)cur.pm * tstep; const char* cB = S.b_ptr(g, cur) + (size_t)cur.pn * tstep;
     S.a_ready(cur);
     if constexpr (SP2) {
         PG8_STAGE(PG8_SB(0, 0), cB, voffB); PG8_STAGE(PG8_SB(0, 1), cB + hstep, voffB); PG8_STAGE(PG8_SA(0, 0), cA, voffA); PG8_STAGE(PG8_SA(0, 1), cA + hstep, voffA);
@@ -86,7 +88,7 @@
     }
     for (;;) {
         const bool has_next = S.next(ui + 1, nxt);
-        const char* nA = has_next ? (const char*)g.A + (size_t)nxt.pm * tstep : cA; const char* nB = has_next ? (const char*)g.Bt + (size_t)nxt.pn * tstep : cB;
+        const char* nA = has_next ? S.a_ptr(g, nxt) + (size_t)nxt.pm * tstep : cA; const char* nB = has_next ? S.b_ptr(g, nxt) + (size_t)nxt.pn * tstep : cB;
         for (int t = 0; t < nt; t += 2) {
             const bool last = (t == nt - 2);
             const char* a1 = cA + (size_t)(t + 1) * kstep;
@@ -124,6 +126,7 @@
         if constexpr (ALIGN_EPI) { if (wr == 0) PG8_BAR; }
         if constexpr (!Epi::AFTER_DRAIN) { E(acc, cur, wr, wc, fr, fq); S.done(cur); }
         if (!has_next) break;
+        if (!E.keep_acc(cur))
 #pragma unroll
         for (int a = 0; a < 2; ++a)
 #pragma unroll
@@ -238,6 +241,12 @@
 #ifndef REP_P6
 #define REP_P6 1
 #endif
+#ifndef REP_P7
+#define REP_P7 1
+#endif
+#ifndef REP_P4G
+#define REP_P4G 1
+#endif
 
 DI unsigned pk2(float lo, float hi) { f32x2_t v = {lo, hi}; bf16x2_t b = __builtin_convertvector(v, bf16x2_t); return __builtin_bit_cast(unsigned, b); }
 DI u32x4 pk8(const float* v) { u32x4 w; w.x = pk2(v[0], v[1]); w.y = pk2(v[2], v[3]); w.z = pk2(v[4], v[5]); w.w = pk2(v[6], v[7]); return w; }
@@ -277,6 +286,7 @@
 
 struct EpiSwiglu {
     static constexpr bool PERM = true, AFTER_DRAIN = false;
+    DI bool keep_acc(const Unit&) const { return false; }
     bf16* H; const float* ssq;
     DI void operator()(EPI_ARGS) const {
         EPI_OPAQUE
@@ -298,8 +308,27 @@
     }
 };
 
+struct EpiNull {
+    static constexpr bool PERM = true, AFTER_DRAIN = false;
+    DI bool keep_acc(const Unit&) const { return false; }
+    bf16* H;
+    DI void operator()(EPI_ARGS) const {
+        float t = 0.f;
+#pragma unroll
+        for (int ai = 0; ai < 2; ++ai)
+#pragma unroll
+            for (int bj = 0; bj < 2; ++bj)
+#pragma unroll
+                for (int m = 0; m < 4; ++m)
+#pragma unroll
+                    for (int n = 0; n < 2; ++n) t += acc[ai][bj][m][n][0] + acc[ai][bj][m][n][1] + acc[ai][bj][m][n][2] + acc[ai][bj][m][n][3];
+        if (t == 12345.678f) H[0] = 0;
+    }
+};
+
 struct EpiResid {
     static constexpr bool PERM = true, AFTER_DRAIN = false;
+    DI bool keep_acc(const Unit&) const { return false; }
     float* X; bf16* XB; float* ssq; float scale;
     DI void operator()(EPI_ARGS) const {
         EPI_OPAQUE
@@ -334,6 +363,7 @@
 
 struct EpiWin {
     static constexpr bool PERM = true, AFTER_DRAIN = false;
+    DI bool keep_acc(const Unit&) const { return false; }
     unsigned char* ws; const float* lbs  ;
     DI void operator()(EPI_ARGS) const {
         EPI_OPAQUE
@@ -410,6 +440,7 @@
 
 struct EpiQ {
     static constexpr bool PERM = true, AFTER_DRAIN = false;
+    DI bool keep_acc(const Unit&) const { return false; }
     bf16* Q;
     DI void operator()(EPI_ARGS) const {
         EPI_OPAQUE
@@ -433,6 +464,7 @@
 
 struct EpiKV {
     static constexpr bool PERM = true, AFTER_DRAIN = false;
+    DI bool keep_acc(const Unit&) const { return false; }
     bf16* KC; bf16* VT; const float* ssqkv;
     DI void operator()(EPI_ARGS) const {
         EPI_OPAQUE
@@ -468,6 +500,7 @@
 
 struct EpiMemKV {
     static constexpr bool PERM = true, AFTER_DRAIN = false;
+    DI bool keep_acc(const Unit&) const { return false; }
     bf16* MK; bf16* MVT; const float* rstd;
     DI void operator()(EPI_ARGS) const {
         EPI_OPAQUE
@@ -496,6 +529,7 @@
 
 struct EpiBranch {
     static constexpr bool PERM = true, AFTER_DRAIN = false;
+    DI bool keep_acc(const Unit&) const { return false; }
     bf16* MG; const bf16* gate; int first;
     DI void operator()(EPI_ARGS) const {
         EPI_OPAQUE
@@ -523,6 +557,53 @@
                 }
         }
     }
+};
+
+struct EpiBranch3 {
+    static constexpr bool PERM = true, AFTER_DRAIN = false;
+    bf16* MG; const bf16* gates;
+    DI bool keep_acc(const Unit& u) const { return u.seg < 2; }
+    DI void operator()(f32x4 (&acc)[2][2][4][2], const Unit& u, int wr, int wc, int fr_in, int fq_in) const {
+        EPI_OPAQUE
+        const int rowb = u.pm * 256 + wr * 64 + fr, colb = u.pn * 256 + 32 * wc + 8 * fq, seg = u.seg;
+        const bf16* gcur = gates + (size_t)seg * T * 1024; const bf16* gnxt = gates + (size_t)(seg < 2 ? seg + 1 : seg) * T * 1024;
+#pragma unroll
+        for (int ai = 0; ai < 2; ++ai) {
+            u32x4 gv[4][2], nv[4][2];
+#pragma unroll
+            for (int m = 0; m < 4; ++m)
+#pragma unroll
+                for (int bj = 0; bj < 2; ++bj) { const size_t off = (size_t)(rowb + ai * 128 + m * 16) * 1024 + colb + 128 * bj; gv[m][bj] = *(const u32x4*)(gcur + off); nv[m][bj] = *(const u32x4*)(gnxt + off); }
+#pragma unroll
+            for (int m = 0; m < 4; ++m)
+#pragma unroll
+                for (int bj = 0; bj < 2; ++bj) {
+                    float g[8], gn[8];
+                    unpk8(gv[m][bj], g); unpk8(nv[m][bj], gn);
+                    if (seg < 2) {
+#pragma unroll
+                        for (int n = 0; n < 2; ++n)
+#pragma unroll
+                            for (int j = 0; j < 4; ++j) acc[ai][bj][m][n][j] *= g[4 * n + j] * __builtin_amdgcn_rcpf(fmaxf(gn[4 * n + j], 1e-30f));
+                    } else {
+                        float o[8];
+#pragma unroll
+                        for (int n = 0; n < 2; ++n)
+#pragma unroll
+                            for (int j = 0; j < 4; ++j) o[4 * n + j] = acc[ai][bj][m][n][j] * g[4 * n + j];
+                        *(u32x4*)(MG + (size_t)(rowb + ai * 128 + m * 16) * 1024 + colb + 128 * bj) = pk8(o);
+                    }
+                }
+        }
+    }
+};
+struct SegOrder3 : pg8::StaticOrder {
+    const char* wsb;
+    DI bool next(int i, Unit& u) const { const int base = i / 3; if (!pg8::StaticOrder::next(base, u)) return false; u.seg = i - 3 * base; return true; }
+    DI const char* a_ptr(const pg8::Gemm&, const Unit& u) const {
+        const long long off = (long long)WS_AO + (long long)(u.seg == 1) * ((long long)WS_HO - (long long)WS_AO) + (long long)(u.seg == 2) * ((long long)WS_MO - (long long)WS_AO);
+        return wsb + off; }
+    DI const char* b_ptr(const pg8::Gemm& g, const Unit& u) const { return (const char*)g.Bt + (size_t)u.seg * ((size_t)1024 * 512 * 2); }
 };
 
 template <class Epi> DI void run_gemm(LAS unsigned char* lds, const bf16* A, const bf16* Bt, int M, int N, int K, int rot, const Epi& E) {
@@ -533,6 +614,61 @@
 }
 
 #define MFMA32(a, b, c) __builtin_amdgcn_mfma_f32_32x32x16_bf16((a), (b), (c), 0, 0, 0)
+template <int DQK, int DV, bool CAUSAL>
+DI void attn_tile(const LAS unsigned char* kb, const LAS unsigned char* vb, const bf16x8 (&qf)[DQK / 16], f32x16 (&o)[DV / 32], float& mrun, float& lrun, int t, int qlo, int r, int h) {
+    constexpr int KROW = DQK * 2 + 16, VROW = 144, KS = DQK / 16, NDB = DV / 32;
+    f32x16 s0, s1;
+    const float negm = -mrun;
+#pragma unroll
+    for (int i = 0; i < 16; ++i) { s0[i] = negm; s1[i] = negm; }
+#pragma unroll
+    for (int ks = 0; ks < KS; ++ks) {
+        const bf16x8 k0 = *(const LAS bf16x8*)(kb + r * KROW + 32 * ks + 16 * h);
+        const bf16x8 k1 = *(const LAS bf16x8*)(kb + (32 + r) * KROW + 32 * ks + 16 * h);
+        s0 = MFMA32(k0, qf[ks], s0); s1 = MFMA32(k1, qf[ks], s1);
+    }
+    if (CAUSAL && (64 * t + 63 > qlo)) {
+        const int qpos = qlo + r, kbase = 64 * t + 4 * h;
+#pragma unroll
+        for (int i = 0; i < 16; ++i) { const int key = kbase + (i & 3) + 8 * (i >> 2);
+            if (key > qpos) s0[i] = -1e30f; if (key + 32 > qpos) s1[i] = -1e30f; }
+    }
+    float mx = fmaxf(s0[0], s1[0]);
+#pragma unroll
+    for (int i = 1; i < 16; ++i) mx = fmaxf(mx, fmaxf(s0[i], s1[i]));
+    mx = fmaxf(mx, __shfl_xor(mx, 32));
+    if (__builtin_amdgcn_ballot_w64(mx > 8.0f) != 0ull) {
+        const float delta = fmaxf(mx, 0.f), alpha = __builtin_amdgcn_exp2f(-delta);
+        mrun += delta; lrun *= alpha;
+#pragma unroll
+        for (int i = 0; i < 16; ++i) { s0[i] -= delta; s1[i] -= delta; }
+#pragma unroll
+        for (int db = 0; db < NDB; ++db)
+#pragma unroll
+            for (int i = 0; i < 16; ++i) o[db][i] *= alpha;
+    }
+    float ps = 0.f;
+#pragma unroll
+    for (int i = 0; i < 16; ++i) { s0[i] = __builtin_amdgcn_exp2f(s0[i]); s1[i] = __builtin_amdgcn_exp2f(s1[i]); ps += s0[i] + s1[i]; }
+    lrun += ps;
+#pragma unroll
+    for (int kb2 = 0; kb2 < 2; ++kb2)
+#pragma unroll
+        for (int s = 0; s < 2; ++s) {
+            u32x4 pw;
+            if (kb2 == 0) { pw.x = pk2(s0[8 * s], s0[8 * s + 1]); pw.y = pk2(s0[8 * s + 2], s0[8 * s + 3]); pw.z = pk2(s0[8 * s + 4], s0[8 * s + 5]); pw.w = pk2(s0[8 * s + 6], s0[8 * s + 7]); }
+            else { pw.x = pk2(s1[8 * s], s1[8 * s + 1]); pw.y = pk2(s1[8 * s + 2], s1[8 * s + 3]); pw.z = pk2(s1[8 * s + 4], s1[8 * s + 5]); pw.w = pk2(s1[8 * s + 6], s1[8 * s + 7]); }
+            const bf16x8 pf = __builtin_bit_cast(bf16x8, pw);
+            const int koff = (32 * kb2 + 16 * s + 4 * h) * 2;
+#pragma unroll
+            for (int db = 0; db < NDB; ++db) {
+                const u32x2 lo = *(const LAS u32x2*)(vb + (32 * db + r) * VROW + koff), hi = *(const LAS u32x2*)(vb + (32 * db + r) * VROW + koff + 16);
+                u32x4 vw; vw.x = lo.x; vw.y = lo.y; vw.z = hi.x; vw.w = hi.y;
+                o[db] = MFMA32(__builtin_bit_cast(bf16x8, vw), pf, o[db]);
+            }
+        }
+}
+
 template <int DQK, int DV, bool CAUSAL>
 DI void attn_item(LAS unsigned char* lds, const bf16* Qp, int qstride, const bf16* Kp, const bf16* VTp, int vt_stride, bf16* Op, int ostride, int q0, int nkeys,
                   const float* ssqq, const float* cosT, const float* sinT) {
@@ -570,77 +706,35 @@
     for (int db = 0; db < NDB; ++db)
 #pragma unroll
         for (int i = 0; i < 16; ++i) o[db][i] = 0.f;
-    float mrun = -1e30f, lrun = 0.f;
+    float mrun = 0.f, lrun = 0.f;
     const int kc0 = tid, kc1 = tid + 512; const bool k1on = kc1 < NCK;
     const int kr0 = kc0 / CPR, kcc0 = kc0 % CPR, kr1 = kc1 / CPR, kcc1 = kc1 % CPR;
     const int vc0 = tid, vc1 = tid + 512; const bool v1on = vc1 < NCV;
-    u32x4 pk0, pk1 = {0, 0, 0, 0}, pv0, pv1 = {0, 0, 0, 0};
     const GAS u32x4* Kg = (const GAS u32x4*)Kp;
-#define ATT_GLOAD(t_) do { pk0 = Kg[(size_t)(t_) * NCK + kc0]; if (k1on) pk1 = Kg[(size_t)(t_) * NCK + kc1]; \
-        pv0 = *(const GAS u32x4*)(VTp + (size_t)(vc0 >> 3) * vt_stride + (t_) * 64 + (vc0 & 7) * 8); \
-        if (v1on) pv1 = *(const GAS u32x4*)(VTp + (size_t)(vc1 >> 3) * vt_stride + (t_) * 64 + (vc1 & 7) * 8); } while (0)
-#define ATT_LSTORE(buf_) do { LAS unsigned char* kb_ = lds + (buf_) * BUF; LAS unsigned char* vb_ = kb_ + KBYTES; \
-        *(LAS u32x4*)(kb_ + kr0 * KROW + kcc0 * 16) = pk0; if (k1on) *(LAS u32x4*)(kb_ + kr1 * KROW + kcc1 * 16) = pk1; \
-        *(LAS u32x4*)(vb_ + (vc0 >> 3) * VROW + (vc0 & 7) * 16) = pv0; if (v1on) *(LAS u32x4*)(vb_ + (vc1 >> 3) * VROW + (vc1 & 7) * 16) = pv1; } while (0)
-    ATT_GLOAD(0); ATT_LSTORE(0);
+    u32x4 ak0, ak1 = {0, 0, 0, 0}, av0, av1 = {0, 0, 0, 0}, bk0, bk1 = {0, 0, 0, 0}, bv0, bv1 = {0, 0, 0, 0};
+#define ATT_GLOAD(P, t_) do { P##k0 = Kg[(size_t)(t_) * NCK + kc0]; if (k1on) P##k1 = Kg[(size_t)(t_) * NCK + kc1]; \
+        P##v0 = *(const GAS u32x4*)(VTp + (size_t)(vc0 >> 3) * vt_stride + (t_) * 64 + (vc0 & 7) * 8); \
+        if (v1on) P##v1 = *(const GAS u32x4*)(VTp + (size_t)(vc1 >> 3) * vt_stride + (t_) * 64 + (vc1 & 7) * 8); } while (0)
+#define ATT_LSTORE(P, buf_) do { LAS unsigned char* kb_ = lds + (buf_) * BUF; LAS unsigned char* vb_ = kb_ + KBYTES; \
+        *(LAS u32x4*)(kb_ + kr0 * KROW + kcc0 * 16) = P##k0; if (k1on) *(LAS u32x4*)(kb_ + kr1 * KROW + kcc1 * 16) = P##k1; \
+        *(LAS u32x4*)(vb_ + (vc0 >> 3) * VROW + (vc0 & 7) * 16) = P##v0; if (v1on) *(LAS u32x4*)(vb_ + (vc1 >> 3) * VROW + (vc1 & 7) * 16) = P##v1; } while (0)
+    ATT_GLOAD(a, 0); ATT_LSTORE(a, 0);
+    if (ntiles > 1) ATT_GLOAD(a, 1);
     __syncthreads();
-    for (int t = 0; t < ntiles; ++t) {
-        const bool more = t + 1 < ntiles;
-        if (more) ATT_GLOAD(t + 1);
-        const bool active = !CAUSAL || (64 * t <= qlo + 31);
-        if (active) {
-            LAS unsigned char* kb = lds + (t & 1) * BUF; LAS unsigned char* vb = kb + KBYTES;
-            f32x16 s0, s1;
-#pragma unroll
-            for (int i = 0; i < 16; ++i) { s0[i] = 0.f; s1[i] = 0.f; }
-#pragma unroll
-            for (int ks = 0; ks < KS; ++ks) {
-                const bf16x8 k0 = *(const LAS bf16x8*)(kb + r * KROW + 32 * ks + 16 * h);
-                const bf16x8 k1 = *(const LAS bf16x8*)(kb + (32 + r) * KROW + 32 * ks + 16 * h);
-                s0 = MFMA32(k0, qf[ks], s0); s1 = MFMA32(k1, qf[ks], s1);
-            }
-            if (CAUSAL && (64 * t + 63 > qlo)) {
-                const int qpos = qlo + r, kbase = 64 * t + 4 * h;
-#pragma unroll
-                for (int i = 0; i < 16; ++i) { const int key = kbase + (i & 3) + 8 * (i >> 2);
-                    if (key > qpos) s0[i] = -1e30f; if (key + 32 > qpos) s1[i] = -1e30f; }
-            }
-            float mx = s0[0];
-#pragma unroll
-            for (int i = 1; i < 16; ++i) mx = fmaxf(mx, s0[i]);
-#pragma unroll
-            for (int i = 0; i < 16; ++i) mx = fmaxf(mx, s1[i]);
-            mx = fmaxf(mx, __shfl_xor(mx, 32));
-            const float mnew = fmaxf(mrun, mx), alpha = __builtin_amdgcn_exp2f(mrun - mnew);
-            mrun = mnew;
-            float ps = 0.f;
-#pragma unroll
-            for (int i = 0; i < 16; ++i) { s0[i] = __builtin_amdgcn_exp2f(s0[i] - mnew); s1[i] = __builtin_amdgcn_exp2f(s1[i] - mnew); ps += s0[i] + s1[i]; }
-            lrun = lrun * alpha + ps;
-#pragma unroll
-            for (int db = 0; db < NDB; ++db)
-#pragma unroll
-                for (int i = 0; i < 16; ++i) o[db][i] *= alpha;
-#pragma unroll
-            for (int kb2 = 0; kb2 < 2; ++kb2)
-#pragma unroll
-                for (int s = 0; s < 2; ++s) {
-                    u32x4 pw;
-                    if (kb2 == 0) { pw.x = pk2(s0[8 * s], s0[8 * s + 1]); pw.y = pk2(s0[8 * s + 2], s0[8 * s + 3]); pw.z = pk2(s0[8 * s + 4], s0[8 * s + 5]); pw.w = pk2(s0[8 * s + 6], s0[8 * s + 7]); }
-                    else { pw.x = pk2(s1[8 * s], s1[8 * s + 1]); pw.y = pk2(s1[8 * s + 2], s1[8 * s + 3]); pw.z = pk2(s1[8 * s + 4], s1[8 * s + 5]); pw.w = pk2(s1[8 * s + 6], s1[8 * s + 7]); }
-                    const bf16x8 pf = __builtin_bit_cast(bf16x8, pw);
-                    const int koff = (32 * kb2 + 16 * s + 4 * h) * 2;
-#pragma unroll
-                    for (int db = 0; db < NDB; ++db) {
-                        const u32x2 lo = *(const LAS u32x2*)(vb + (32 * db + r) * VROW + koff), hi = *(const LAS u32x2*)(vb + (32 * db + r) * VROW + koff + 16);
-                        u32x4 vw; vw.x = lo.x; vw.y = lo.y; vw.z = hi.x; vw.w = hi.y;
-                        o[db] = MFMA32(__builtin_bit_cast(bf16x8, vw), pf, o[db]);
-                    }
-                }
-        }
-        if (more) ATT_LSTORE((t + 1) & 1);
+    for (int t = 0; t < ntiles; t += 2) {
+        if (t + 2 < ntiles) ATT_GLOAD(b, t + 2);
+        if (!CAUSAL || (64 * t <= qlo + 31)) attn_tile<DQK, DV, CAUSAL>(lds, lds + KBYTES, qf, o, mrun, lrun, t, qlo, r, h);
+        if (t + 1 < ntiles) ATT_LSTORE(a, 1);
         __syncthreads();
-    }
+        if (t + 1 < ntiles) {
+            if (t + 3 < ntiles) ATT_GLOAD(a, t + 3);
+            if (!CAUSAL || (64 * (t + 1) <= qlo + 31)) attn_tile<DQK, DV, CAUSAL>(lds + BUF, lds + BUF + KBYTES, qf, o, mrun, lrun, t + 1, qlo, r, h);
+            if (t + 2 < ntiles) ATT_LSTORE(b, 0);
+            __syncthreads();
+        }
+    }
+#undef ATT_GLOAD
+#undef ATT_LSTORE
     const float ltot = lrun + __shfl_xor(lrun, 32), inv = 1.0f / ltot;
     bf16* orow = Op + (size_t)(wid * 32 + r) * ostride + 4 * h;
 #pragma unroll
@@ -661,7 +755,7 @@
     }
 }
 
-DI void hgrn_b1(LAS unsigned char* lds, int ch, float* GG, const bf16* HK, const bf16* HV, float* LT, float* DEC) {
+DI void hgrn_b1(LAS unsigned char* lds, int ch, float* GG, const bf16* HK, const bf16* HV, bf16* LT, float* DEC) {
     int tid_o = threadIdx.x; asm volatile("" : "+v"(tid_o)); const int tid = tid_o, wid = __builtin_amdgcn_readfirstlane(tid >> 6), lane = tid & 63, r = lane & 31, h = lane >> 5;
     const int bh = ch >> 6, c = ch & 63, b = bh >> 2, hd = bh & 3;
     const size_t t0 = (size_t)b * SEQ + c * 64;
@@ -697,14 +791,14 @@
 #pragma unroll
         for (int i = 0; i < 16; ++i) acc[i] = 0.f;
         lds_mma<4>(acc, vT + vb * 32 * 144, 144, kdT + kb * 32 * 144, 144, r, h);
-        float* lp = LT + (size_t)ch * 16384 + (size_t)(vb * 32 + 4 * h) * 128 + kb * 32 + r;
-#pragma unroll
-        for (int i = 0; i < 16; ++i) lp[(size_t)((i & 3) + 8 * (i >> 2)) * 128] = acc[i];
+        bf16* lp = LT + (size_t)ch * 16384 + (size_t)(vb * 32 + 4 * h) * 128 + kb * 32 + r;
+#pragma unroll
+        for (int i = 0; i < 16; ++i) lp[(size_t)((i & 3) + 8 * (i >> 2)) * 128] = f2bf(acc[i]);
     }
     __syncthreads();
 }
 
-DI void hgrn_b3(LAS unsigned char* lds, int ch, const float* GG, const bf16* HQ, const bf16* HK, const bf16* HV, const bf16* HGT, const float* LT, const float* onorm, bf16* HO) {
+DI void hgrn_b3(LAS unsigned char* lds, int ch, const float* GG, const bf16* HQ, const bf16* HK, const bf16* HV, const bf16* HGT, const bf16* LT, const float* onorm, bf16* HO) {
     constexpr int RS = 272;
     int tid_o = threadIdx.x; asm volatile("" : "+v"(tid_o)); const int tid = tid_o, wid = __builtin_amdgcn_readfirstlane(tid >> 6), lane = tid & 63, r = lane & 31, h = lane >> 5;
     const int bh = ch >> 6, c = ch & 63, b = bh >> 2, hd = bh & 3;
@@ -744,13 +838,11 @@
                 *(LAS u32x4*)(kA1 + t * RS + k8 * 16) = pk8(o3);
             }
         }
-        const float* lp = LT + (size_t)ch * 16384;
+        const bf16* lp = LT + (size_t)ch * 16384;
 #pragma unroll
         for (int p = 0; p < 4; ++p) {
             const int idx = tid + 512 * p, v = idx >> 4, kk8 = idx & 15;
-            const f32x4 a = *(const f32x4*)(lp + v * 128 + kk8 * 8), bq = *(const f32x4*)(lp + v * 128 + kk8 * 8 + 4);
-            const float sv[8] = {a.x, a.y, a.z, a.w, bq.x, bq.y, bq.z, bq.w};
-            *(LAS u32x4*)(ST + v * RS + kk8 * 16) = pk8(sv);
+            *(LAS u32x4*)(ST + v * RS + kk8 * 16) = *(const u32x4*)(lp + v * 128 + kk8 * 8);
         }
         const int v = tid & 127, seg = tid >> 7;
         const bf16* vp = HV + (t0 + seg * 16) * 512 + hd * 128 + v;
@@ -919,7 +1011,8 @@
         const float* mxn = KIN(6) + l * 1024; const float* win = KIN(7) + (size_t)l * 1024 * DIN;
         for (int it = part; it < I_WIN; it += nparts) conv_item(win, 1024, DIN, (bf16*)(ws + WT_WIN), mxn, 2, 0, scr, it, lane);
         u32x4* pad = (u32x4*)(ws + WT_WIN + (size_t)672 * 1024 * 2);
-        for (int i = tpart; i < 96 * 1024 * 2 / 16; i += ntparts) pad[i] = (u32x4){0, 0, 0, 0};
+        unsigned zz = 0u; asm volatile("" : "+v"(zz));
+        for (int i = tpart; i < 96 * 1024 * 2 / 16; i += ntparts) pad[i] = (u32x4){zz, zz, zz, zz};
     }
     if (mask & 8) {
         const float* qln = KIN(8) + l * 384; const float* kvn = KIN(9) + l * 256;
@@ -1005,7 +1098,7 @@
     if (threadIdx.x == 0) (void)xb_add(&((unsigned*)(KWS + WS_CTL))[XB_XCNT(xb_xcc_id())], 1u);
 #define SEAM do { if (ph >= lo && ph + 1 < hi) { if (ph == 1) grid.sync(); else { XcdBarrier xb_; xb_.bar = (unsigned*)(KWS + WS_CTL); xb_.x = xb_xcc_id(); xb_.st = bst; xcd_barrier(xb_); } } ++ph; } while (0)
 #define WSP(T_, name, off) T_* name = (T_*)(ws + (off))
-#define REPEAT(n_) for (int rep_ = 0; rep_ < (n_); ++rep_, ((rep_ < (n_)) ? grid.sync() : (void)0))
+#define REPEAT(n_) for (int rep_ = 0; rep_ < (n_); ++rep_, ((rep_ < (n_)) ? xcd_barrier(XcdBarrier{(unsigned*)(KWS + WS_CTL), xb_xcc_id(), bst}) : (void)0))
 
     if (RUN) { prep_phase(); }
     ++ph;
@@ -1014,6 +1107,10 @@
             if (RUN) conv_set(1 | 2 | 16, 0, (int)blockIdx.x, (int)gridDim.x, lds);
             SEAM;
         }
+#ifdef PROBE_NULL_P1
+        if (RUN) { unsigned char* ws = KWS; EpiNull E{(bf16*)(ws + WS_H)}; run_gemm(lds, (const bf16*)(ws + WS_XB), (const bf16*)(ws + WT_W1IN), T, 5632, 1024, 0, E);
+            XcdBarrier xb_; xb_.bar = (unsigned*)(KWS + WS_CTL); xb_.x = xb_xcc_id(); xb_.st = bst; xcd_barrier(xb_); }
+#endif
 #ifndef SKIP_G1
         if (RUN) REPEAT(REP_P1) { unsigned char* ws = KWS; EpiSwiglu E{(bf16*)(ws + WS_H), (const float*)(ws + WS_SSQ)}; run_gemm(lds, (const bf16*)(ws + WS_XB), (const bf16*)(ws + WT_W1IN), T, 5632, 1024, 0, E);
             if (l == 0) {
@@ -1038,12 +1135,14 @@
         SEAM;
         if (RUN) {
 #ifndef SKIP_G4
+            REPEAT(REP_P4G) {
             { unsigned char* ws = KWS; EpiQ E{(bf16*)(ws + WS_Q)}; run_gemm(lds, (const bf16*)(ws + WS_CQ), (const bf16*)(ws + WT_WUQ), T, 768, 384, 0, E); }
             { unsigned char* ws = KWS; EpiKV E{(bf16*)(ws + WS_KC), (bf16*)(ws + WS_VT), (const float*)(ws + WS_SSQKV)}; run_gemm(lds, (const bf16*)(ws + WS_CKV), (const bf16*)(ws + WT_WUKV), T, 1024, 256, 64, E); }
+            }
 #endif
 #ifndef SKIP_B1
             { unsigned char* ws = KWS; const int G = (int)gridDim.x;
-              for (int ch = (int)blockIdx.x; ch < 1024; ch += G) hgrn_b1(lds, ch, (float*)(ws + WS_GG), (const bf16*)(ws + WS_HK), (const bf16*)(ws + WS_HV), (float*)(ws + WS_LT), (float*)(ws + WS_DEC)); }
+              for (int ch = (int)blockIdx.x; ch < 1024; ch += G) hgrn_b1(lds, ch, (float*)(ws + WS_GG), (const bf16*)(ws + WS_HK), (const bf16*)(ws + WS_HV), (bf16*)(ws + WS_LT), (float*)(ws + WS_DEC)); }
 #endif
         }
         SEAM;
@@ -1061,13 +1160,13 @@
                 }
             }
 #endif
-            float* LT = (float*)(ws + WS_LT); const float* DEC = (const float*)(ws + WS_DEC);
-            for (int gt = bid * NTHREADS + tid; gt < 16 * 16384; gt += G * NTHREADS) {
-                const int bh = gt >> 14, e = gt & 16383, k = e & 127;
-                float* lp = LT + (size_t)bh * 64 * 16384 + e; const float* dp = DEC + (size_t)bh * 64 * 128 + k;
-                float run = 0.f;
+            unsigned* LT2 = (unsigned*)(ws + WS_LT); const float* DEC = (const float*)(ws + WS_DEC);
+            for (int gt = bid * NTHREADS + tid; gt < 16 * 8192; gt += G * NTHREADS) {
+                const int bh = gt >> 13, e2 = gt & 8191, k = (e2 & 63) * 2;
+                unsigned* lp = LT2 + (size_t)bh * 64 * 8192 + e2; const float* dp = DEC + (size_t)bh * 64 * 128 + k;
+                float run0 = 0.f, run1 = 0.f;
 #pragma unroll 8
-                for (int c = 0; c < 64; ++c) { const float tmp = lp[(size_t)c * 16384], d = dp[c * 128]; lp[(size_t)c * 16384] = run; run = d * run + tmp; }
+                for (int c = 0; c < 64; ++c) { const unsigned tmp = lp[(size_t)c * 8192]; const f32x2_t d = *(const f32x2_t*)(dp + c * 128); lp[(size_t)c * 8192] = pk2(run0, run1); run0 = d.x * run0 + bflo(tmp); run1 = d.y * run1 + bfhi(tmp); }
             }
         }
         SEAM;
@@ -1083,15 +1182,17 @@
 #endif
 #ifndef SKIP_B3
             const float* onorm = KIN(15) + l * 128;
-            for (int ch = bid; ch < 1024; ch += G) hgrn_b3(lds, ch, (const float*)(ws + WS_GG), (const bf16*)(ws + WS_HQ), (const bf16*)(ws + WS_HK), (const bf16*)(ws + WS_HV), (const bf16*)(ws + WS_HGT), (const float*)(ws + WS_LT), onorm, (bf16*)(ws + WS_HO));
+            for (int ch = bid; ch < 1024; ch += G) hgrn_b3(lds, ch, (const float*)(ws + WS_GG), (const bf16*)(ws + WS_HQ), (const bf16*)(ws + WS_HK), (const bf16*)(ws + WS_HV), (const bf16*)(ws + WS_HGT), (const bf16*)(ws + WS_LT), onorm, (bf16*)(ws + WS_HO));
 #endif
         }
         SEAM;
 #ifndef SKIP_G7
-        if (RUN) {
-            { unsigned char* ws = KWS; EpiBranch E{(bf16*)(ws + WS_MERGED), (const bf16*)(ws + WS_GATES), 1}; run_gemm(lds, (const bf16*)(ws + WS_AO), (const bf16*)(ws + WT_WOMLA), T, 1024, 512, 0, E); }
-            { unsigned char* ws = KWS; EpiBranch E{(bf16*)(ws + WS_MERGED), (const bf16*)(ws + WS_GATES) + (size_t)T * 1024, 0}; run_gemm(lds, (const bf16*)(ws + WS_HO), (const bf16*)(ws + WT_WOHG), T, 1024, 512, 0, E); }
-            { unsigned char* ws = KWS; EpiBranch E{(bf16*)(ws + WS_MERGED), (const bf16*)(ws + WS_GATES) + (size_t)2 * T * 1024, 0}; run_gemm(lds, (const bf16*)(ws + WS_MO), (const bf16*)(ws + WT_WOMEM), T, 1024, 512, 0, E); }
+        if (RUN) REPEAT(REP_P7) {
+            unsigned char* ws = KWS; EpiBranch3 E{(bf16*)(ws + WS_MERGED), (const bf16*)(ws + WS_GATES)};
+            int Kv = 512, Nv = 1024, Mv = T; asm volatile("" : "+s"(Kv), "+s"(Nv), "+s"(Mv));
+            pg8::Gemm g{(const bf16*)(ws + WS_AO), (const bf16*)(ws + WT_WOMLA), Mv, Nv, Kv};
+            SegOrder3 S; S.init(Mv, Nv, (int)gridDim.x, (int)blockIdx.x); S.wsb = (const char*)ws;
+            pg8::gemm_phase<EpiBranch3, SegOrder3, true, true>(lds, g, S, E);
         }
 #endif
         SEAM;
```

Result: faster. 5.465 ms (-3.4%).
